# Kernel tuning notes

Measured on AMD Instinct MI355X. Metric: run time of the kernel, lower is better.

Reference implementation:

```python
"""Two layers of a hybrid diffusion / flow-matching backbone over latent tokens.

Inputs:
  x      (BATCH, SEQ, D_MODEL)     noisy latent tokens, flattened grid (row = t // GRID_W, col = t % GRID_W)
  c      (BATCH, D_MODEL)          per-sample conditioning vector (timestep + pooled condition)
  ctx    (BATCH, CTX_LEN, D_MODEL) context tokens, an un-noised prefix through the same trunk weights
  c_ctx  (D_MODEL,)                learned constant conditioning vector for context tokens
  + per-layer parameters stacked along a leading DEPTH axis.
Output:
  (BATCH, SEQ, D_MODEL) latent stream after the final RMSNorm.

Each layer: adaLN-modulated RMSNorm -> one combined input projection whose columns feed three
parallel token mixers (2-D Fourier mixing, 2-D neighbourhood attention with context keys,
chunked spatial-gating MLP) plus per-channel merge gates -> per-branch projections to D_MODEL,
sigmoid-gated sum, one output projection -> gated residual; then adaLN-modulated RMSNorm ->
gated MLP with a centred depthwise convolution -> gated residual.
"""
import jax, jax.numpy as jnp
from jax import lax
import numpy as np

D_MODEL = 2048
BATCH = 4
SEQ = 4096
DEPTH = 2

GRID_W = 64
CTX_LEN = 256
HEAD_DIM = 128
F_GROUPS = 4
F_W = F_GROUPS * HEAD_DIM
NA_HEADS = 8
NA_W = NA_HEADS * HEAD_DIM
NA_KH = 8
NA_KW = 16
C_GROUPS = 4
C_W = C_GROUPS * HEAD_DIM
CHUNK = 128
D_FF = 5632
CONV_W = 3
EPS = 1e-6
NEG_INF = -1e30

OFF_F = 0
OFF_Q = OFF_F + F_W
OFF_K = OFF_Q + NA_W
OFF_V = OFF_K + NA_W
OFF_C = OFF_V + NA_W
OFF_GATE = OFF_C + 2 * C_W
IN_W = OFF_GATE + 3 * D_MODEL


def rms_norm(x, w):
    x32 = x.astype(jnp.float32)
    y = x32 * lax.rsqrt(jnp.mean(x32 * x32, axis=-1, keepdims=True) + EPS)
    return (y * w.astype(jnp.float32)).astype(x.dtype)


def modulate(h, shift, scale):
    return h * (1 + scale) + shift


def split_proj(p):
    return (p[..., OFF_F:OFF_Q], p[..., OFF_Q:OFF_K], p[..., OFF_K:OFF_V],
            p[..., OFF_V:OFF_C], p[..., OFF_C:OFF_GATE], p[..., OFF_GATE:])


def fourier_mix(xf):
    b, n, _ = xf.shape
    xg = xf.astype(jnp.float32).reshape(b, n, F_GROUPS, HEAD_DIM)
    y = jnp.fft.fftn(xg, axes=(1, 3), norm="ortho").real
    return y.reshape(b, n, F_W).astype(xf.dtype)


def spatial_gating(z, norm_w, ws, bs):
    b, n, _ = z.shape
    z = jax.nn.gelu(z, approximate=False)
    u, v = jnp.split(z, 2, axis=-1)
    v32 = v.astype(jnp.float32).reshape(b, n, C_GROUPS, HEAD_DIM)
    v32 = (v32 - v32.mean(-1, keepdims=True)) * lax.rsqrt(v32.var(-1, keepdims=True) + EPS)
    vn = (v32.reshape(b, n, C_W) * norm_w.astype(jnp.float32)).astype(z.dtype)
    vc = vn.reshape(b, n // CHUNK, CHUNK, C_GROUPS, HEAD_DIM)
    sp = jnp.einsum('gij,bcjgd->bcigd', ws, vc) + bs.T[:, :, None]
    return u * sp.reshape(b, n, C_W)


def depthwise_conv(x, w, bias):
    n = x.shape[1]
    pad = CONV_W // 2
    xp = jnp.pad(x, ((0, 0), (pad, pad), (0, 0)))
    y = bias
    for tap in range(CONV_W):
        y = y + xp[:, tap:tap + n] * w[tap]
    return y


def conv_ffn(h, w_up, conv_w, conv_b, w_down):
    a, gv = jnp.split(h @ w_up, 2, axis=-1)
    a = depthwise_conv(a, conv_w, conv_b)
    return (jax.nn.silu(a) * gv) @ w_down


def context_attention(q, k, v):
    b, l, _ = q.shape
    qh = q.reshape(b, l, NA_HEADS, HEAD_DIM)
    kh = k.reshape(b, l, NA_HEADS, HEAD_DIM)
    vh = v.reshape(b, l, NA_HEADS, HEAD_DIM)
    s = jnp.einsum('bqhd,bkhd->bhqk', qh, kh, preferred_element_type=jnp.float32) * (HEAD_DIM ** -0.5)
    p = jax.nn.softmax(s, axis=-1).astype(v.dtype)
    return jnp.einsum('bhqk,bkhd->bqhd', p, vh).reshape(b, l, NA_W)


def neighborhood_attention(q, k, v, k_ctx, v_ctx, rpb):
    b, s, _ = q.shape
    rows = s // GRID_W
    kh = min(NA_KH, rows)
    scale = HEAD_DIM ** -0.5
    qg = q.reshape(b, rows, GRID_W, NA_HEADS, HEAD_DIM)
    kg = k.reshape(b, rows, GRID_W, NA_HEADS, HEAD_DIM)
    vg = v.reshape(b, rows, GRID_W, NA_HEADS, HEAD_DIM)
    kc = k_ctx.reshape(b, -1, NA_HEADS, HEAD_DIM)
    vc = v_ctx.reshape(b, -1, NA_HEADS, HEAD_DIM)
    cols = np.arange(GRID_W)
    c_start = np.clip(cols - NA_KW // 2, 0, GRID_W - NA_KW)
    col_in = (cols[None, :] >= c_start[:, None]) & (cols[None, :] < c_start[:, None] + NA_KW)
    dc_idx = np.clip(cols[None, :] - cols[:, None] + NA_KW - 1, 0, 2 * NA_KW - 2)

    def row_block(r):
        r_start = jnp.clip(r - kh // 2, 0, rows - kh)
        k_blk = lax.dynamic_slice_in_dim(kg, r_start, kh, axis=1)
        v_blk = lax.dynamic_slice_in_dim(vg, r_start, kh, axis=1)
        q_row = lax.dynamic_index_in_dim(qg, r, axis=1, keepdims=False)
        s_win = jnp.einsum('bqhd,bkwhd->bhqkw', q_row, k_blk,
                           preferred_element_type=jnp.float32) * scale
        dr_idx = r_start + jnp.arange(kh) - r + NA_KH - 1
        bias = rpb[:, dr_idx[None, :, None], dc_idx[:, None, :]]
        s_win = jnp.where(col_in[:, None, :], s_win + bias.astype(jnp.float32), NEG_INF)
        s_ctx = jnp.einsum('bqhd,blhd->bhql', q_row, kc,
                           preferred_element_type=jnp.float32) * scale
        scores = jnp.concatenate([s_win.reshape(b, NA_HEADS, GRID_W, kh * GRID_W), s_ctx], axis=-1)
        p = jax.nn.softmax(scores, axis=-1).astype(v.dtype)
        p_win = p[..., :kh * GRID_W].reshape(b, NA_HEADS, GRID_W, kh, GRID_W)
        p_ctx = p[..., kh * GRID_W:]
        return (jnp.einsum('bhqkw,bkwhd->bqhd', p_win, v_blk)
                + jnp.einsum('bhql,blhd->bqhd', p_ctx, vc))

    out = lax.map(row_block, jnp.arange(rows))
    return jnp.moveaxis(out, 0, 1).reshape(b, s, NA_W)


def gated_merge(f, att, z, gates, norm_w, ws, bs, w_f_out, w_na_out, w_c_out, w_o):
    a_f = fourier_mix(f) @ w_f_out
    a_na = att @ w_na_out
    a_c = spatial_gating(z, norm_w, ws, bs) @ w_c_out
    g_f, g_na, g_c = jnp.split(jax.nn.sigmoid(gates), 3, axis=-1)
    return (g_f * a_f + g_na * a_na + g_c * a_c) @ w_o


def setup_inputs(seed: int = 0) -> dict:
    key = jax.random.key(seed)
    ks = jax.random.split(key, 24)
    f32 = jnp.float32
    nrm = lambda k, shape, s: jax.random.normal(k, shape, f32) * s
    d = D_MODEL
    return {
        "x": nrm(ks[0], (BATCH, SEQ, d), 1.0),
        "c": nrm(ks[1], (BATCH, d), 1.0),
        "ctx": nrm(ks[2], (BATCH, CTX_LEN, d), 1.0),
        "c_ctx": nrm(ks[3], (d,), 1.0),
        "ada_w": nrm(ks[4], (DEPTH, d, 6 * d), 0.5 * d ** -0.5),
        "ada_b": nrm(ks[5], (DEPTH, 6 * d), 0.01),
        "norm1_w": 1.0 + nrm(ks[6], (DEPTH, d), 0.02),
        "norm2_w": 1.0 + nrm(ks[7], (DEPTH, d), 0.02),
        "w_in": nrm(ks[8], (DEPTH, d, IN_W), d ** -0.5),
        "na_rpb": nrm(ks[9], (DEPTH, NA_HEADS, 2 * NA_KH - 1, 2 * NA_KW - 1), 0.1),
        "gmlp_norm_w": 1.0 + nrm(ks[10], (DEPTH, C_W), 0.02),
        "gmlp_ws": nrm(ks[11], (DEPTH, C_GROUPS, CHUNK, CHUNK), CHUNK ** -0.5),
        "gmlp_bs": 1.0 + nrm(ks[12], (DEPTH, C_GROUPS, CHUNK), 0.02),
        "w_f_out": nrm(ks[13], (DEPTH, F_W, d), F_W ** -0.5),
        "w_na_out": nrm(ks[14], (DEPTH, NA_W, d), NA_W ** -0.5),
        "w_c_out": nrm(ks[15], (DEPTH, C_W, d), C_W ** -0.5),
        "w_o": nrm(ks[16], (DEPTH, d, d), d ** -0.5),
        "ffn_up": nrm(ks[17], (DEPTH, d, 2 * D_FF), d ** -0.5),
        "ffn_conv_w": nrm(ks[18], (DEPTH, CONV_W, D_FF), CONV_W ** -0.5),
        "ffn_conv_b": nrm(ks[19], (DEPTH, D_FF), 0.01),
        "ffn_down": nrm(ks[20], (DEPTH, D_FF, d), D_FF ** -0.5),
        "final_norm_w": 1.0 + nrm(ks[21], (d,), 0.02),
    }


def reference(x, c, ctx, c_ctx, ada_w, ada_b, norm1_w, norm2_w, w_in, na_rpb, gmlp_norm_w,
              gmlp_ws, gmlp_bs, w_f_out, w_na_out, w_c_out, w_o, ffn_up, ffn_conv_w, ffn_conv_b,
              ffn_down, final_norm_w):
    xc = ctx
    silu_c = jax.nn.silu(c)
    silu_cc = jax.nn.silu(c_ctx)
    for l in range(DEPTH):
        last = l == DEPTH - 1
        mod_lat = (silu_c @ ada_w[l] + ada_b[l])[:, None, :]
        mod_ctx = silu_cc @ ada_w[l] + ada_b[l]
        sh1, sc1, g1, sh2, sc2, g2 = jnp.split(mod_lat, 6, axis=-1)
        csh1, csc1, cg1, csh2, csc2, cg2 = jnp.split(mod_ctx, 6, axis=-1)
        mix_w = (gmlp_norm_w[l], gmlp_ws[l], gmlp_bs[l], w_f_out[l], w_na_out[l], w_c_out[l], w_o[l])
        ffn_w = (ffn_up[l], ffn_conv_w[l], ffn_conv_b[l], ffn_down[l])

        hc = modulate(rms_norm(xc, norm1_w[l]), csh1, csc1)
        if last:
            k_ctx, v_ctx = jnp.split(hc @ w_in[l][:, OFF_K:OFF_C], 2, axis=-1)
        else:
            f_c, q_c, k_ctx, v_ctx, z_c, gate_c = split_proj(hc @ w_in[l])
            att_c = context_attention(q_c, k_ctx, v_ctx)
            xc = xc + cg1 * gated_merge(f_c, att_c, z_c, gate_c, *mix_w)
            hc2 = modulate(rms_norm(xc, norm2_w[l]), csh2, csc2)
            xc = xc + cg2 * conv_ffn(hc2, *ffn_w)

        h = modulate(rms_norm(x, norm1_w[l]), sh1, sc1)
        f, q, k, v, z, gate = split_proj(h @ w_in[l])
        att = neighborhood_attention(q, k, v, k_ctx, v_ctx, na_rpb[l])
        x = x + g1 * gated_merge(f, att, z, gate, *mix_w)
        h2 = modulate(rms_norm(x, norm2_w[l]), sh2, sc2)
        x = x + g2 * conv_ffn(h2, *ffn_w)
    return rms_norm(x, final_norm_w)
```

## Files before the change

kernel.hip:

```cpp
#include <hip/hip_runtime.h>
#include <hip/hip_cooperative_groups.h>
#include <cstdio>
#include <cstdint>
namespace cg = cooperative_groups;

#define LAS __attribute__((address_space(3)))
typedef unsigned short bf16_t;
typedef short bf16x8 __attribute__((ext_vector_type(8)));
typedef float f32x4 __attribute__((ext_vector_type(4)));
typedef float f32x2 __attribute__((ext_vector_type(2)));
typedef unsigned u32x4 __attribute__((ext_vector_type(4)));
typedef unsigned u32x2 __attribute__((ext_vector_type(2)));

constexpr int DM = 2048, MLAT = 16384, MT = 17408;
constexpr int INW = 10752, DFF = 5632, UPW = 11264;
constexpr int OFF_Q = 512, OFF_K = 1536, OFF_V = 2560, OFF_C = 3584, OFF_G = 4608;
constexpr float EPS = 1e-6f;
constexpr size_t MiB = 1u << 20;
constexpr size_t WS_CTL = 0;
constexpr size_t CTL_ZERO_BYTES = 1 * MiB;
constexpr size_t WS_MODS = 4096;
constexpr size_t WS_BAR = 512 * 1024;
constexpr size_t WS_DFTD = 1 * MiB;
constexpr size_t WS_XC = 2 * MiB;
constexpr size_t WS_WIN = 10 * MiB;
constexpr size_t WS_WBR = 52 * MiB;
constexpr size_t WS_WO = 60 * MiB;
constexpr size_t WS_WUP = 68 * MiB;
constexpr size_t WS_WDN = 112 * MiB;
constexpr size_t WS_XN = 134 * MiB;
constexpr size_t WS_BIG = 202 * MiB;
constexpr size_t WS_HMID = 576 * MiB;
constexpr size_t WS_DFT = WS_HMID;
constexpr size_t WS_PQT = WS_HMID + 64 * MiB;
constexpr size_t WS_VT = WS_HMID + 96 * MiB;
constexpr size_t WS_DFTC = WS_HMID + 128 * MiB;
constexpr size_t WS_PQTC = WS_HMID + 132 * MiB;
constexpr size_t WS_VTC = WS_HMID + 164 * MiB;
constexpr size_t WS_TMP = WS_HMID;
constexpr size_t WS_END = 763 * MiB;
constexpr int LDS_BYTES = 147456;

#define LDS_WAIT() asm volatile("s_waitcnt lgkmcnt(0)" ::: "memory")
__device__ __forceinline__ unsigned cvt_pk_bf16(float lo, float hi) { unsigned r; asm volatile("v_cvt_pk_bf16_f32 %0, %1, %2" : "=v"(r) : "v"(lo), "v"(hi)); return r; }
__device__ __forceinline__ int fresh_lane() { unsigned z; asm volatile("v_mov_b32 %0, 0" : "=v"(z)); return (int)__builtin_amdgcn_mbcnt_hi(~0u, __builtin_amdgcn_mbcnt_lo(~0u, z)); }
__device__ __forceinline__ float bf2f(unsigned short b) { return __uint_as_float((unsigned)b << 16); }
__device__ __forceinline__ float bflo(unsigned w) { return __uint_as_float(w << 16); }
__device__ __forceinline__ float bfhi(unsigned w) { return __uint_as_float(w & 0xffff0000u); }
__device__ __forceinline__ float shx(float v, int o, int lane) { return __int_as_float(__builtin_amdgcn_ds_bpermute((lane ^ o) << 2, __float_as_int(v))); }
__device__ __forceinline__ float wave_sum(float v, int lane) {
#pragma unroll
    for (int o = 1; o < 64; o <<= 1) v += shx(v, o, lane);
    return v;
}
__device__ __forceinline__ float fsigmoid(float x) { return __builtin_amdgcn_rcpf(1.0f + __builtin_amdgcn_exp2f(-1.44269504089f * x)); }
__device__ __forceinline__ float fsilu(float x) { return x * fsigmoid(x); }
__device__ __forceinline__ f32x2 gelu_pk(f32x2 v) {
    const f32x2 av = __builtin_elementwise_abs(v), d = av * 0.2316418882f + 1.0f;
    f32x2 t; t.x = __builtin_amdgcn_rcpf(d.x); t.y = __builtin_amdgcn_rcpf(d.y);
    f32x2 q = t * 0.5307027145f + (-0.7265760135f); q = q * t + 0.7107068705f; q = q * t + (-0.142248368f); q = q * t + 0.127414796f; q = q * t;
    const f32x2 s = (v * v) * (-0.72134752044f);
    f32x2 e; e.x = __builtin_amdgcn_exp2f(s.x); e.y = __builtin_amdgcn_exp2f(s.y);
    const f32x2 m = v * (q * e), r = v - m;
    f32x2 o; o.x = v.x < 0.f ? m.x : r.x; o.y = v.y < 0.f ? m.y : r.y; return o;
}

namespace pg8 {
constexpr int BM = 256, BK = 64, HALF = 128, HTB = HALF * BK * 2, STAGE_BYTES = 8 * HTB, NXCD = 8, WGM = 8;
__host__ __device__ __forceinline__ int lds_byte(int r, int c) { const int st = (r >> 4) * 2 + (c >> 5), rr = r & 15, cc = c & 31, ob = rr * 64 + cc * 2; return st * 1024 + (ob ^ (((ob >> 9) & 1) << 5)); }
__host__ __device__ __forceinline__ void stage_rc(int b, int& R, int& C) { const int st = b / 1024, sb = b % 1024, swz = sb ^ (((sb >> 9) & 1) << 5); R = (st >> 1) * 16 + swz / 64; C = (st & 1) * 32 + (swz % 64) / 2; }
__host__ __device__ __forceinline__ int perm32(int rho) { const int n = rho >> 4, i = rho & 15; return 8 * (i >> 2) + 4 * n + (i & 3); }

struct Unit { const char* A; const char* B; int nt, pm, pn, aux; };

struct StaticOrder {
    int nM, nN, nwg, G, c;
    __device__ void init(int nM_, int nN_, int G_, int c_) { nM = nM_; nN = nN_; nwg = nM * nN; G = G_; c = c_; }
    __device__ bool next(int i, int& pm, int& pn) const {
        const long L = (long)i * G + c; if (L >= nwg) return false;
        int wgid = (int)L; { const int q = nwg / NXCD, r = nwg % NXCD, xcd = wgid % NXCD, off = wgid / NXCD; wgid = (xcd < r ? xcd * (q + 1) : r * (q + 1) + (xcd - r) * q) + off; }
        const int nig = WGM * nN, gid = wgid / nig, fm = gid * WGM, gsz = (nM - fm) < WGM ? (nM - fm) : WGM;
        pm = fm + ((wgid % nig) % gsz); pn = (wgid % nig) / gsz; return true;
    }
};

template <class Epi, class Sched>
__device__ __forceinline__ void gemm_phase(LAS unsigned char* lds, const int tid, const int lda, const int ldb, const Sched& S, const Epi& E) {
    const int wid = __builtin_amdgcn_readfirstlane(tid >> 6), lane = tid & 63, wr = wid >> 2, wc = wid & 3, fr = lane & 15, fq = lane >> 4;
    unsigned voffA[2], voffB[2];
#pragma unroll
    for (int i = 0; i < 2; ++i) { int R, C; stage_rc(tid * 16 + i * 8192, R, C); const int Rb = Epi::PERM ? ((R & ~31) + perm32(R & 31)) : R;
        voffA[i] = (unsigned)(R * lda + C) * 2u; voffB[i] = (unsigned)(Rb * ldb + C) * 2u; }
    const size_t kstep = (size_t)(BK * 2);
    const size_t hstepA = (size_t)HALF * lda * 2, hstepB = (size_t)HALF * ldb * 2;
    const unsigned ldsw = (unsigned)wid * 1024u;
    const int aoff = lds_byte(wr * 64 + fr, fq * 8), boff = lds_byte(wc * 32 + fr, fq * 8);
#define PG8_SA(b, h) (((b) * 2 + (h)) * HTB)
#define PG8_SB(b, h) ((4 + (b) * 2 + (h)) * HTB)
#define PG8_STAGE(bufoff, gbase, voff) do { _Pragma("unroll") for (int _i = 0; _i < 2; ++_i) \
        __builtin_amdgcn_global_load_lds((const unsigned*)((const char*)(gbase) + (voff)[_i]), (LAS unsigned*)(lds + (bufoff) + ldsw + _i * 8192), 16, 0, 0); } while (0)
#define PG8_LDA(dst, b, h) do { _Pragma("unroll") for (int m = 0; m < 4; ++m) _Pragma("unroll") for (int k = 0; k < 2; ++k) dst[m][k] = *(const LAS bf16x8*)(lds + PG8_SA(b, h) + aoff + m * 2048 + k * 1024); } while (0)
#define PG8_LDB(dst, b, h) do { _Pragma("unroll") for (int n = 0; n < 2; ++n) _Pragma("unroll") for (int k = 0; k < 2; ++k) dst[n][k] = *(const LAS bf16x8*)(lds + PG8_SB(b, h) + boff + n * 2048 + k * 1024); } while (0)
#define PG8_MMA(ai, bj, At, Bt) do { __builtin_amdgcn_s_setprio(1); _Pragma("unroll") for (int m = 0; m < 4; ++m) _Pragma("unroll") for (int n = 0; n < 2; ++n) _Pragma("unroll") for (int k = 0; k < 2; ++k) \
        acc[ai][bj][m][n] = __builtin_amdgcn_mfma_f32_16x16x32_bf16(Bt[n][k], At[m][k], acc[ai][bj][m][n], 0, 0, 0); __builtin_amdgcn_s_setprio(0); } while (0)
#define PG8_WAIT_V(n) asm volatile("s_waitcnt vmcnt(" #n ")" ::: "memory")
#define PG8_WAIT_L(n) asm volatile("s_waitcnt lgkmcnt(" #n ")" ::: "memory")
#define PG8_BAR __builtin_amdgcn_s_barrier()
#define PG8_SCHED __builtin_amdgcn_sched_barrier(0)
    Unit cur, nxt; int ui = 0;
    if (!S.next(0, cur)) return;
    f32x4 acc[2][2][4][2];
#pragma unroll
    for (int a = 0; a < 2; ++a)
#pragma unroll
        for (int b = 0; b < 2; ++b)
#pragma unroll
            for (int m = 0; m < 4; ++m)
#pragma unroll
                for (int n = 0; n < 2; ++n) acc[a][b][m][n] = (f32x4){0.f, 0.f, 0.f, 0.f};
    bf16x8 At[4][2], B0[2][2], B1[2][2];
    const char* cA = cur.A; const char* cB = cur.B;
    {
        PG8_STAGE(PG8_SB(0, 0), cB, voffB); PG8_STAGE(PG8_SB(0, 1), cB + hstepB, voffB); PG8_STAGE(PG8_SA(0, 0), cA, voffA); PG8_STAGE(PG8_SA(0, 1), cA + hstepA, voffA);
        if (wr == 1) PG8_BAR;
        PG8_WAIT_V(2); PG8_BAR;
        PG8_STAGE(PG8_SB(1, 0), cB + kstep, voffB); PG8_STAGE(PG8_SA(1, 0), cA + kstep, voffA); PG8_STAGE(PG8_SB(1, 1), cB + hstepB + kstep, voffB);
        PG8_WAIT_V(6); PG8_BAR;
    }
    for (;;) {
        const bool has_next = S.next(ui + 1, nxt);
        const char* nA = has_next ? nxt.A : cA; const char* nB = has_next ? nxt.B : cB;
        const int nt = cur.nt;
        for (int t = 0; t < nt; t += 2) {
            const bool last = (t == nt - 2);
            const char* a1 = cA + (size_t)(t + 1) * kstep;
            const char* a2 = last ? nA : cA + (size_t)(t + 2) * kstep; const char* b2 = last ? nB : cB + (size_t)(t + 2) * kstep;
            const char* a3 = a2 + kstep; const char* b3 = b2 + kstep;
            PG8_LDB(B0, 0, 0); PG8_LDB(B1, 0, 1); PG8_SCHED; PG8_LDA(At, 0, 0); PG8_STAGE(PG8_SA(1, 1), a1 + hstepA, voffA);
            PG8_WAIT_V(8); PG8_WAIT_L(0); PG8_BAR; PG8_MMA(0, 0, At, B0); PG8_MMA(0, 1, At, B1); PG8_BAR; PG8_SCHED;
            PG8_LDA(At, 0, 1); PG8_STAGE(PG8_SB(0, 0), b2, voffB); PG8_STAGE(PG8_SB(0, 1), b2 + hstepB, voffB); PG8_STAGE(PG8_SA(0, 0), a2, voffA);
            PG8_WAIT_V(8); PG8_WAIT_L(0); PG8_BAR; PG8_MMA(1, 0, At, B0); PG8_MMA(1, 1, At, B1); PG8_BAR; PG8_SCHED;
            PG8_LDB(B0, 1, 0); PG8_LDB(B1, 1, 1); PG8_SCHED; PG8_LDA(At, 1, 0); PG8_STAGE(PG8_SA(0, 1), a2 + hstepA, voffA);
            PG8_WAIT_V(8); PG8_WAIT_L(0); PG8_BAR; PG8_MMA(0, 0, At, B0); PG8_MMA(0, 1, At, B1); PG8_BAR; PG8_SCHED;
            PG8_LDA(At, 1, 1); PG8_STAGE(PG8_SB(1, 0), b3, voffB); PG8_STAGE(PG8_SB(1, 1), b3 + hstepB, voffB); PG8_STAGE(PG8_SA(1, 0), a3, voffA);
            PG8_WAIT_V(8); PG8_WAIT_L(0); PG8_BAR; PG8_MMA(1, 0, At, B0); PG8_MMA(1, 1, At, B1); PG8_BAR; PG8_SCHED;
        }
        if (wr == 0) PG8_BAR;
        E(acc, cur, wr, wc);
        if (!has_next) break;
#pragma unroll
        for (int a = 0; a < 2; ++a)
#pragma unroll
            for (int b = 0; b < 2; ++b)
#pragma unroll
                for (int m = 0; m < 4; ++m)
#pragma unroll
                    for (int n = 0; n < 2; ++n) acc[a][b][m][n] = (f32x4){0.f, 0.f, 0.f, 0.f};
        cur = nxt; cA = nA; cB = nB; ++ui;
        if (wr == 1) PG8_BAR;
    }
    PG8_WAIT_V(0);
    PG8_BAR;
#undef PG8_SA
#undef PG8_SB
#undef PG8_STAGE
#undef PG8_LDA
#undef PG8_LDB
#undef PG8_MMA
#undef PG8_WAIT_V
#undef PG8_WAIT_L
#undef PG8_BAR
#undef PG8_SCHED
}
}
using pg8::Unit;
typedef const f32x4 (&AccRef)[2][2][4][2];

struct SchedGrid {
    pg8::StaticOrder so; const char* A; const char* B; size_t tsA, tsB; int nt, nextra, ex_pm0, ex_pn0, ex_w;
    __device__ __forceinline__ bool next(int i, Unit& u) const {
        int pm, pn;
        if (!so.next(i, pm, pn)) { const long e = (long)i * so.G + so.c - so.nwg; if (e >= nextra) return false; pm = ex_pm0 + (int)e / ex_w; pn = ex_pn0 + (int)e % ex_w; }
        u.A = A + (size_t)pm * tsA; u.B = B + (size_t)pn * tsB; u.nt = nt; u.pm = pm; u.pn = pn; u.aux = 0; return true;
    }
};
struct SchedBranch {
    pg8::StaticOrder so; const char* proj; const char* wbr;
    __device__ __forceinline__ bool next(int i, Unit& u) const {
        int pm, pn; if (!so.next(i / 3, pm, pn)) return false;
        const int br = i % 3; const int acol = br == 0 ? 0 : (br == 1 ? OFF_Q : OFF_C), koff = br == 0 ? 0 : (br == 1 ? 512 : 1536);
        u.A = proj + ((size_t)pm * 256 * INW + acol) * 2; u.B = wbr + ((size_t)pn * 256 * DM + koff) * 2; u.nt = br == 1 ? 16 : 8; u.pm = pm; u.pn = pn; u.aux = br; return true;
    }
};
struct SchedF1 {
    const char* dftd; const char* proj; int G, c, nctx;
    __device__ __forceinline__ bool next(int i, Unit& u) const {
        const int L = i * G + c; { const char* ap = dftd; asm volatile("" : "+s"(ap)); u.A = ap; } u.nt = 2; u.pm = 0;
        if (L < 256) { const int b = L >> 6, g = (L >> 4) & 3, pn = L & 15; u.B = proj + ((size_t)(b * 4096 + pn * 256) * INW + g * 128) * 2; u.pn = pn; u.aux = b * 4 + g; return true; }
        const int e = L - 256; if (e >= nctx) return false;
        const int b = e >> 2, g = e & 3; u.B = proj + ((size_t)(MLAT + b * 256) * INW + g * 128) * 2; u.pn = 0; u.aux = 16 + b * 4 + g; return true;
    }
};
struct SchedF2 {
    const char* dft; const char* pqt; const char* dftc; const char* pqtc; int G, c, nctx;
    __device__ __forceinline__ bool next(int i, Unit& u) const {
        const int L = i * G + c;
        if (L < 128) { const int b = L >> 5, pm = (L >> 1) & 15, pn = L & 1; u.A = dft + (size_t)pm * 256 * 8192 * 2; u.B = pqt + (size_t)(b * 512 + pn * 256) * 8192 * 2; u.nt = 128; u.pm = pm; u.pn = pn; u.aux = b; return true; }
        const int e = L - 128; if (e >= nctx) return false;
        const int b = e >> 1, pn = e & 1; u.A = dftc; u.B = pqtc + (size_t)(b * 512 + pn * 256) * 8192 * 2; u.nt = 8; u.pm = 0; u.pn = pn; u.aux = 4 + b; return true;
    }
};

struct EpiInProj {
    static constexpr bool PERM = true;
    bf16_t* proj; bf16_t* vt; bf16_t* vtc;
    __device__ __forceinline__ void operator()(AccRef acc, const Unit& u, int wr, int wc) const {
        const int ln_ = fresh_lane(), fr = ln_ & 15, fq = ln_ >> 4;
        const int pm = u.pm, pn = u.pn; const int row0 = pm * 256 + wr * 64 + fr, col0 = pn * 256 + wc * 32 + 8 * fq;
        if (pn >= 10 && pn < 14) {
            const int vc0 = col0 - OFF_V;
#pragma unroll
            for (int ai = 0; ai < 2; ++ai)
#pragma unroll
                for (int m = 0; m < 4; ++m) {
                    const int row = row0 + ai * 128 + m * 16; bf16_t* dst; size_t stride;
                    if (pm < 64) { const int b = pm >> 4; dst = vt + (size_t)b * 1024 * 4096 + (row - b * 4096); stride = 4096; }
                    else { const int b = pm - 64; dst = vtc + (size_t)b * 1024 * 256 + (row - MLAT - b * 256); stride = 256; }
#pragma unroll
                    for (int bj = 0; bj < 2; ++bj)
#pragma unroll
                        for (int n = 0; n < 2; ++n) { const f32x4 v = acc[ai][bj][m][n]; const unsigned w0 = cvt_pk_bf16(v[0], v[1]), w1 = cvt_pk_bf16(v[2], v[3]);
                            bf16_t* d = dst + (size_t)(vc0 + bj * 128 + n * 4) * stride;
                            d[0] = (bf16_t)(w0 & 0xffffu); d[stride] = (bf16_t)(w0 >> 16); d[2 * stride] = (bf16_t)(w1 & 0xffffu); d[3 * stride] = (bf16_t)(w1 >> 16); }
                }
            return;
        }
        const int act = pn < 14 ? 0 : (pn < 18 ? 1 : 2); const float sc = (pn >= 2 && pn < 6) ? 0.08838834764831845f : 1.0f;
#pragma unroll
        for (int ai = 0; ai < 2; ++ai)
#pragma unroll
            for (int m = 0; m < 4; ++m) { bf16_t* rowp = proj + (size_t)(row0 + ai * 128 + m * 16) * INW + col0;
#pragma unroll
                for (int bj = 0; bj < 2; ++bj) { f32x4 v0 = acc[ai][bj][m][0], v1 = acc[ai][bj][m][1];
                    if (act == 1) { f32x2 a = gelu_pk((f32x2){v0[0], v0[1]}), b = gelu_pk((f32x2){v0[2], v0[3]}), c = gelu_pk((f32x2){v1[0], v1[1]}), d = gelu_pk((f32x2){v1[2], v1[3]});
                        v0 = (f32x4){a.x, a.y, b.x, b.y}; v1 = (f32x4){c.x, c.y, d.x, d.y}; }
                    else if (act == 2) { v0 = (f32x4){fsigmoid(v0[0]), fsigmoid(v0[1]), fsigmoid(v0[2]), fsigmoid(v0[3])}; v1 = (f32x4){fsigmoid(v1[0]), fsigmoid(v1[1]), fsigmoid(v1[2]), fsigmoid(v1[3])}; }
                    else { v0 = v0 * sc; v1 = v1 * sc; }
                    u32x4 w; w.x = cvt_pk_bf16(v0[0], v0[1]); w.y = cvt_pk_bf16(v0[2], v0[3]); w.z = cvt_pk_bf16(v1[0], v1[1]); w.w = cvt_pk_bf16(v1[2], v1[3]);
                    *(u32x4*)(rowp + bj * 128) = w; } }
    }
};
struct EpiPlain {
    static constexpr bool PERM = true;
    bf16_t* out; int ld;
    __device__ __forceinline__ void operator()(AccRef acc, const Unit& u, int wr, int wc) const {
        const int ln_ = fresh_lane(), fr = ln_ & 15, fq = ln_ >> 4;
        const int row0 = u.pm * 256 + wr * 64 + fr, col0 = u.pn * 256 + wc * 32 + 8 * fq;
#pragma unroll
        for (int ai = 0; ai < 2; ++ai)
#pragma unroll
            for (int m = 0; m < 4; ++m) { bf16_t* rowp = out + (size_t)(row0 + ai * 128 + m * 16) * ld + col0;
#pragma unroll
                for (int bj = 0; bj < 2; ++bj) { const f32x4 v0 = acc[ai][bj][m][0], v1 = acc[ai][bj][m][1];
                    u32x4 w; w.x = cvt_pk_bf16(v0[0], v0[1]); w.y = cvt_pk_bf16(v0[2], v0[3]); w.z = cvt_pk_bf16(v1[0], v1[1]); w.w = cvt_pk_bf16(v1[2], v1[3]);
                    *(u32x4*)(rowp + bj * 128) = w; } }
    }
};
struct EpiF1 {
    static constexpr bool PERM = true;
    bf16_t* pqt; bf16_t* pqtc;
    __device__ __forceinline__ void operator()(AccRef acc, const Unit& u, int wr, int wc) const {
        const int ln_ = fresh_lane(), fr = ln_ & 15, fq = ln_ >> 4;
        const int aux = u.aux; const bool isc = aux >= 16; const int bg = aux & 15, b = bg >> 2, g = bg & 3;
        bf16_t* base = (isc ? pqtc : pqt) + (size_t)(b * 512 + g * 128) * 8192; const int half = isc ? 256 : 4096;
        const int n0 = u.pn * 256 + wc * 32 + 8 * fq;
#pragma unroll
        for (int ai = 0; ai < 2; ++ai)
#pragma unroll
            for (int m = 0; m < 4; ++m) { bf16_t* rowp = base + (size_t)(wr * 64 + m * 16 + fr) * 8192 + ai * half + n0;
#pragma unroll
                for (int bj = 0; bj < 2; ++bj) { const f32x4 v0 = acc[ai][bj][m][0], v1 = acc[ai][bj][m][1];
                    u32x4 w; w.x = cvt_pk_bf16(v0[0], v0[1]); w.y = cvt_pk_bf16(v0[2], v0[3]); w.z = cvt_pk_bf16(v1[0], v1[1]); w.w = cvt_pk_bf16(v1[2], v1[3]);
                    *(u32x4*)(rowp + bj * 128) = w; } }
    }
};
struct EpiF2 {
    static constexpr bool PERM = true;
    bf16_t* proj;
    __device__ __forceinline__ void operator()(AccRef acc, const Unit& u, int wr, int wc) const {
        const int ln_ = fresh_lane(), fr = ln_ & 15, fq = ln_ >> 4;
        const int aux = u.aux; const bool isc = aux >= 4; const int rowbase = isc ? MLAT + (aux - 4) * 256 : aux * 4096;
        const float sc = isc ? 0.005524271728019903f : 0.0013810679320049757f;
        const int row0 = rowbase + u.pm * 256 + wr * 64 + fr, col0 = u.pn * 256 + wc * 32 + 8 * fq;
#pragma unroll
        for (int ai = 0; ai < 2; ++ai)
#pragma unroll
            for (int m = 0; m < 4; ++m) { bf16_t* rowp = proj + (size_t)(row0 + ai * 128 + m * 16) * INW + col0;
#pragma unroll
                for (int bj = 0; bj < 2; ++bj) { const f32x4 v0 = acc[ai][bj][m][0] * sc, v1 = acc[ai][bj][m][1] * sc;
                    u32x4 w; w.x = cvt_pk_bf16(v0[0], v0[1]); w.y = cvt_pk_bf16(v0[2], v0[3]); w.z = cvt_pk_bf16(v1[0], v1[1]); w.w = cvt_pk_bf16(v1[2], v1[3]);
                    *(u32x4*)(rowp + bj * 128) = w; } }
    }
};
struct EpiBranch {
    static constexpr bool PERM = false;
    const bf16_t* proj; float* tmp; bf16_t* merged;
    __device__ __forceinline__ void operator()(AccRef acc, const Unit& u, int wr, int wc) const {
        const int ln_ = fresh_lane(), fr = ln_ & 15, fq = ln_ >> 4;
        const int br = u.aux; const int col0 = u.pn * 256 + wc * 32 + 4 * fq;
#pragma unroll
        for (int ai = 0; ai < 2; ++ai)
#pragma unroll
            for (int m = 0; m < 4; ++m) { const size_t row = (size_t)(u.pm * 256 + ai * 128 + wr * 64 + m * 16 + fr);
#pragma unroll
                for (int bj = 0; bj < 2; ++bj)
#pragma unroll
                    for (int n = 0; n < 2; ++n) { const int col = col0 + bj * 128 + n * 16;
                        const u32x2 gw = *(const u32x2*)(proj + row * INW + OFF_G + br * DM + col);
                        f32x4 v = acc[ai][bj][m][n] * (f32x4){bflo(gw.x), bfhi(gw.x), bflo(gw.y), bfhi(gw.y)};
                        float* tp = tmp + row * DM + col;
                        if (br == 0) { *(f32x4*)tp = v; }
                        else if (br == 1) { *(f32x4*)tp = *(const f32x4*)tp + v; }
                        else { v = v + *(const f32x4*)tp; u32x2 w; w.x = cvt_pk_bf16(v[0], v[1]); w.y = cvt_pk_bf16(v[2], v[3]); *(u32x2*)(merged + row * DM + col) = w; } } }
    }
};
struct EpiResid {
    static constexpr bool PERM = false;
    const float* src_lat; const float* src_ctx; float* dst_lat; float* dst_ctx; const float* gate;
    __device__ __forceinline__ void operator()(AccRef acc, const Unit& u, int wr, int wc) const {
        const int ln_ = fresh_lane(), fr = ln_ & 15, fq = ln_ >> 4;
        const int pm = u.pm; const int b = pm < 64 ? (pm >> 4) : 4; const float* g = gate + (size_t)b * 12288; const int col0 = u.pn * 256 + wc * 32 + 4 * fq;
        const float* s0 = pm < 64 ? src_lat + (size_t)pm * 256 * DM : src_ctx + (size_t)(pm - 64) * 256 * DM;
        float* d0 = pm < 64 ? dst_lat + (size_t)pm * 256 * DM : dst_ctx + (size_t)(pm - 64) * 256 * DM;
        f32x4 gv[2][2];
#pragma unroll
        for (int bj = 0; bj < 2; ++bj)
#pragma unroll
            for (int n = 0; n < 2; ++n) gv[bj][n] = *(const f32x4*)(g + col0 + bj * 128 + n * 16);
#pragma unroll
        for (int ai = 0; ai < 2; ++ai)
#pragma unroll
            for (int m = 0; m < 4; ++m) { const size_t ro = (size_t)(ai * 128 + wr * 64 + m * 16 + fr) * DM;
#pragma unroll
                for (int bj = 0; bj < 2; ++bj)
#pragma unroll
                    for (int n = 0; n < 2; ++n) { const int col = col0 + bj * 128 + n * 16;
                        *(f32x4*)(d0 + ro + col) = *(const f32x4*)(s0 + ro + col) + gv[bj][n] * acc[ai][bj][m][n]; } }
    }
};

struct Args { const float* in[22]; float* out; unsigned char* ws; int ph_lo, ph_hi; };

__device__ __forceinline__ void transpose_item(const float* W, int N, bf16_t* WT, int ldk, int koff, LAS float* scr, int item, int lane) {
    const int nblk = N / 32, kb = item / nblk, nb = item % nblk, k0 = 64 * kb, n0 = 32 * nb;
#pragma unroll 8
    for (int i = 0; i < 32; ++i) { const int kk = 2 * i + (lane >> 5); scr[kk * 33 + (lane & 31)] = W[(size_t)(k0 + kk) * N + n0 + (lane & 31)]; }
    LDS_WAIT(); asm volatile("" ::: "memory");
    const int c = lane & 7;
#pragma unroll
    for (int j = 0; j < 4; ++j) { const int n = (lane >> 3) + 8 * j; const LAS float* s = scr + (8 * c) * 33 + n;
        u32x4 o; o.x = cvt_pk_bf16(s[0 * 33], s[1 * 33]); o.y = cvt_pk_bf16(s[2 * 33], s[3 * 33]); o.z = cvt_pk_bf16(s[4 * 33], s[5 * 33]); o.w = cvt_pk_bf16(s[6 * 33], s[7 * 33]);
        *(u32x4*)(WT + (size_t)(n0 + n) * ldk + koff + k0 + 8 * c) = o; }
    LDS_WAIT(); asm volatile("" ::: "memory");
}
__device__ __forceinline__ void convert_weights(const Args& a, int l, LAS float* scr, int gw, int NGW, int lane) {
    unsigned char* ws = a.ws;
    const float* w_in = a.in[8] + (size_t)l * DM * INW; const float* w_f = a.in[13] + (size_t)l * 512 * DM; const float* w_na = a.in[14] + (size_t)l * 1024 * DM;
    const float* w_c = a.in[15] + (size_t)l * 512 * DM; const float* w_o = a.in[16] + (size_t)l * DM * DM; const float* w_up = a.in[17] + (size_t)l * DM * UPW; const float* w_dn = a.in[20] + (size_t)l * DFF * DM;
    constexpr int I_IN = 32 * 336, I_F = 8 * 64, I_NA = 16 * 64, I_C = 8 * 64, I_O = 32 * 64, I_UP = 32 * 352, I_DN = 88 * 64;
    constexpr int NITEMS = I_IN + I_F + I_NA + I_C + I_O + I_UP + I_DN;
    for (int it = gw; it < NITEMS; it += NGW) {
        int r = it;
        if (r < I_IN) { transpose_item(w_in, INW, (bf16_t*)(ws + WS_WIN), DM, 0, scr, r, lane); continue; } r -= I_IN;
        if (r < I_F) { transpose_item(w_f, DM, (bf16_t*)(ws + WS_WBR), DM, 0, scr, r, lane); continue; } r -= I_F;
        if (r < I_NA) { transpose_item(w_na, DM, (bf16_t*)(ws + WS_WBR), DM, 512, scr, r, lane); continue; } r -= I_NA;
        if (r < I_C) { transpose_item(w_c, DM, (bf16_t*)(ws + WS_WBR), DM, 1536, scr, r, lane); continue; } r -= I_C;
        if (r < I_O) { transpose_item(w_o, DM, (bf16_t*)(ws + WS_WO), DM, 0, scr, r, lane); continue; } r -= I_O;
        if (r < I_UP) { transpose_item(w_up, UPW, (bf16_t*)(ws + WS_WUP), DM, 0, scr, r, lane); continue; } r -= I_UP;
        transpose_item(w_dn, DM, (bf16_t*)(ws + WS_WDN), DFF, 0, scr, r, lane);
    }
}
__device__ __forceinline__ void dft_tables(unsigned char* ws, const LAS float* lut, int gw, int NGW, int lane) {
    bf16_t* dft = (bf16_t*)(ws + WS_DFT); bf16_t* dftc = (bf16_t*)(ws + WS_DFTC);
    for (int it = gw; it < 4096 + 256; it += NGW) {
        if (it < 4096) { const int k = it;
            for (int i = 0; i < 16; ++i) { const int n0 = (i * 64 + lane) * 8; const int nn = n0 & 4095, sh = n0 >= 4096 ? 1024 : 0; float v[8];
#pragma unroll
                for (int e = 0; e < 8; ++e) v[e] = lut[((k * (nn + e)) + sh) & 4095];
                u32x4 w; w.x = cvt_pk_bf16(v[0], v[1]); w.y = cvt_pk_bf16(v[2], v[3]); w.z = cvt_pk_bf16(v[4], v[5]); w.w = cvt_pk_bf16(v[6], v[7]);
                *(u32x4*)(dft + (size_t)k * 8192 + n0) = w; }
        } else { const int k = it - 4096; const int n0 = lane * 8; const int nn = n0 & 255, sh = n0 >= 256 ? 1024 : 0; float v[8];
#pragma unroll
            for (int e = 0; e < 8; ++e) v[e] = lut[((((k * (nn + e)) & 255) * 16) + sh) & 4095];
            u32x4 w; w.x = cvt_pk_bf16(v[0], v[1]); w.y = cvt_pk_bf16(v[2], v[3]); w.z = cvt_pk_bf16(v[4], v[5]); w.w = cvt_pk_bf16(v[6], v[7]);
            *(u32x4*)(dftc + (size_t)k * 8192 + n0) = w; }
    }
}
__device__ __forceinline__ void mods_items(const Args& a, int gw, int NGW, int lane) {
    float* mods = (float*)(a.ws + WS_MODS);
    for (int it = gw; it < 768; it += NGW) {
        const int l = it / 384, rem = it % 384, cch = rem >> 3, kp = rem & 7; const int col = cch * 256 + lane * 4, k0 = kp * 256;
        float sv[5][4];
#pragma unroll
        for (int r = 0; r < 5; ++r)
#pragma unroll
            for (int i = 0; i < 4; ++i) { const int k = k0 + lane + 64 * i; const float cv = r < 4 ? a.in[1][r * DM + k] : a.in[3][k]; sv[r][i] = fsilu(cv); }
        f32x4 acc[5];
#pragma unroll
        for (int r = 0; r < 5; ++r) acc[r] = (f32x4){0.f, 0.f, 0.f, 0.f};
        const float* wbase = a.in[4] + ((size_t)l * DM + k0) * 12288 + col;
#pragma unroll
        for (int i = 0; i < 4; ++i) {
#pragma unroll 8
            for (int ll = 0; ll < 64; ++ll) { const f32x4 w = *(const f32x4*)(wbase + (size_t)(i * 64 + ll) * 12288);
#pragma unroll
                for (int r = 0; r < 5; ++r) { const float s = __int_as_float(__builtin_amdgcn_readlane(__float_as_int(sv[r][i]), ll)); acc[r] += w * s; } }
        }
        if (kp == 0) { const f32x4 bv = *(const f32x4*)(a.in[5] + (size_t)l * 12288 + col);
#pragma unroll
            for (int r = 0; r < 5; ++r) acc[r] += bv; }
#pragma unroll
        for (int r = 0; r < 5; ++r) { float* d = mods + ((size_t)l * 5 + r) * 12288 + col; atomicAdd(d, acc[r][0]); atomicAdd(d + 1, acc[r][1]); atomicAdd(d + 2, acc[r][2]); atomicAdd(d + 3, acc[r][3]); }
    }
}
__device__ __forceinline__ void norm_rows(const float* xlat, const float* xctx, const float* w, const float* mods_l, int shoff, int scoff, bf16_t* XN, int nrows, int gw, int NGW, int lane) {
    for (int row = gw; row < nrows; row += NGW) {
        const float* xr = row < MLAT ? xlat + (size_t)row * DM : xctx + (size_t)(row - MLAT) * DM; const int b = row < MLAT ? (row >> 12) : 4;
        const float* sh = mods_l + (size_t)b * 12288 + shoff; const float* sc = mods_l + (size_t)b * 12288 + scoff;
        f32x4 v[8]; float ss = 0.f;
#pragma unroll
        for (int j = 0; j < 8; ++j) { v[j] = *(const f32x4*)(xr + 4 * lane + 256 * j); ss += (v[j][0] * v[j][0] + v[j][1] * v[j][1]) + (v[j][2] * v[j][2] + v[j][3] * v[j][3]); }
        const float rstd = rsqrtf(wave_sum(ss, lane) * (1.0f / DM) + EPS);
#pragma unroll
        for (int j = 0; j < 8; ++j) { const int col = 4 * lane + 256 * j; const f32x4 wv = *(const f32x4*)(w + col), scv = *(const f32x4*)(sc + col), shv = *(const f32x4*)(sh + col);
            const f32x4 o = (v[j] * rstd * wv) * (scv + 1.0f) + shv; u32x2 pk; pk.x = cvt_pk_bf16(o[0], o[1]); pk.y = cvt_pk_bf16(o[2], o[3]);
            *(u32x2*)(XN + (size_t)row * DM + col) = pk; }
    }
}
__device__ __forceinline__ void final_norm(float* x, const float* w, int gw, int NGW, int lane) {
    for (int row = gw; row < MLAT; row += NGW) { float* xr = x + (size_t)row * DM; f32x4 v[8]; float ss = 0.f;
#pragma unroll
        for (int j = 0; j < 8; ++j) { v[j] = *(const f32x4*)(xr + 4 * lane + 256 * j); ss += (v[j][0] * v[j][0] + v[j][1] * v[j][1]) + (v[j][2] * v[j][2] + v[j][3] * v[j][3]); }
        const float rstd = rsqrtf(wave_sum(ss, lane) * (1.0f / DM) + EPS);
#pragma unroll
        for (int j = 0; j < 8; ++j) { const int col = 4 * lane + 256 * j; *(f32x4*)(xr + col) = v[j] * rstd * *(const f32x4*)(w + col); } }
}
__device__ __forceinline__ void sgu_unit(bf16_t* proj, int row0, int g, const float* nw, const float* wsg, const float* bsg, LAS unsigned char* lds, int tid) {
    LAS bf16_t* vnt = (LAS bf16_t*)lds;
    const int lane = tid & 63, wid = tid >> 6, fr = lane & 15, fq = lane >> 4;
    {
        const int j = tid >> 2, q = tid & 3; const bf16_t* src = proj + (size_t)(row0 + j) * INW + OFF_C + 512 + g * 128 + q * 32;
        float v[32];
#pragma unroll
        for (int i = 0; i < 4; ++i) { const u32x4 w = *(const u32x4*)(src + 8 * i);
            v[8 * i + 0] = bflo(w.x); v[8 * i + 1] = bfhi(w.x); v[8 * i + 2] = bflo(w.y); v[8 * i + 3] = bfhi(w.y); v[8 * i + 4] = bflo(w.z); v[8 * i + 5] = bfhi(w.z); v[8 * i + 6] = bflo(w.w); v[8 * i + 7] = bfhi(w.w); }
        float s = 0.f;
#pragma unroll
        for (int e = 0; e < 32; ++e) s += v[e];
        s += shx(s, 1, lane); s += shx(s, 2, lane); const float mean = s * (1.0f / 128.0f);
        float qv = 0.f;
#pragma unroll
        for (int e = 0; e < 32; ++e) { v[e] -= mean; qv += v[e] * v[e]; }
        qv += shx(qv, 1, lane); qv += shx(qv, 2, lane); const float rstd = rsqrtf(qv * (1.0f / 128.0f) + EPS);
#pragma unroll
        for (int e = 0; e < 32; e += 2) { const int d = q * 32 + e; const unsigned w = cvt_pk_bf16(v[e] * rstd * nw[g * 128 + d], v[e + 1] * rstd * nw[g * 128 + d + 1]);
            vnt[d * 136 + j] = (bf16_t)(w & 0xffffu); vnt[(d + 1) * 136 + j] = (bf16_t)(w >> 16); }
    }
    __syncthreads();
    {
        const int i = 16 * wid + fr;
        bf16x8 wf[4];
#pragma unroll
        for (int ks = 0; ks < 4; ++ks) { const float* wp = wsg + (size_t)i * 128 + 32 * ks + 8 * fq; const f32x4 a = *(const f32x4*)wp, b = *(const f32x4*)(wp + 4);
            u32x4 w; w.x = cvt_pk_bf16(a[0], a[1]); w.y = cvt_pk_bf16(a[2], a[3]); w.z = cvt_pk_bf16(b[0], b[1]); w.w = cvt_pk_bf16(b[2], b[3]); wf[ks] = __builtin_bit_cast(bf16x8, w); }
        const float bias = bsg[i];
        bf16_t* up = proj + (size_t)(row0 + i) * INW + OFF_C + g * 128 + 4 * fq;
#pragma unroll
        for (int nt = 0; nt < 8; ++nt) { f32x4 acc = (f32x4){0.f, 0.f, 0.f, 0.f};
#pragma unroll
            for (int ks = 0; ks < 4; ++ks) { const bf16x8 af = *(const LAS bf16x8*)((const LAS unsigned char*)vnt + (16 * nt + fr) * 272 + (32 * ks + 8 * fq) * 2);
                acc = __builtin_amdgcn_mfma_f32_16x16x32_bf16(af, wf[ks], acc, 0, 0, 0); }
            const u32x2 uw = *(const u32x2*)(up + 16 * nt); u32x2 o;
            o.x = cvt_pk_bf16(bflo(uw.x) * (acc[0] + bias), bfhi(uw.x) * (acc[1] + bias)); o.y = cvt_pk_bf16(bflo(uw.y) * (acc[2] + bias), bfhi(uw.y) * (acc[3] + bias));
            *(u32x2*)(up + 16 * nt) = o; }
    }
    __syncthreads();
}
template <bool LAT>
__device__ __forceinline__ void attn_task(bf16_t* proj, const bf16_t* vt, const bf16_t* vtc, const float* rpb, int t, int lane) {
    constexpr int NCH = LAT ? 16 : 8, WCH = LAT ? 8 : 0;
    const int fr = lane & 15, fq = lane >> 4;
    int b, h, r = 0, cgp = 0, qrow;
    if (LAT) { cgp = t & 3; r = (t >> 2) & 63; h = (t >> 8) & 7; b = t >> 11; qrow = b * 4096 + r * 64 + cgp * 16 + fr; }
    else { const int qg = t & 15; h = (t >> 4) & 7; b = t >> 7; qrow = MLAT + b * 256 + qg * 16 + fr; }
    bf16_t* qp = proj + (size_t)qrow * INW + OFF_Q + h * 128;
    bf16x8 qf[4];
#pragma unroll
    for (int ks = 0; ks < 4; ++ks) qf[ks] = *(const bf16x8*)(qp + ks * 32 + fq * 8);
    const int rs = r < 4 ? 0 : (r > 60 ? 56 : r - 4);
    const int cb = cgp == 0 ? 0 : (cgp == 1 ? 8 : (cgp == 2 ? 24 : 32));
    float S[NCH][8];
    const int kap = 8 * (fr >> 2) + (fr & 3);
    const bf16_t* kbase = proj + OFF_K + h * 128 + fq * 8;
    bf16x8 kf[2][8];
#define ATT_LOADK(buf, c) do { _Pragma("unroll") for (int tt = 0; tt < 2; ++tt) { \
        const int krow = ((c) < WCH) ? (b * 4096 + (rs + (c)) * 64 + cb + kap + 4 * tt) : (MLAT + b * 256 + 32 * ((c) - WCH) + kap + 4 * tt); \
        const bf16_t* kp = kbase + (size_t)krow * INW; \
        _Pragma("unroll") for (int ks = 0; ks < 4; ++ks) kf[buf][tt * 4 + ks] = *(const bf16x8*)(kp + ks * 32); } } while (0)
    ATT_LOADK(0, 0);
#pragma unroll
    for (int c = 0; c < NCH; ++c) {
        if (c + 1 < NCH) ATT_LOADK((c + 1) & 1, c + 1);
        __builtin_amdgcn_sched_barrier(0);
#pragma unroll
        for (int tt = 0; tt < 2; ++tt) {
            f32x4 acc = (f32x4){0.f, 0.f, 0.f, 0.f};
#pragma unroll
            for (int ks = 0; ks < 4; ++ks) acc = __builtin_amdgcn_mfma_f32_16x16x32_bf16(kf[c & 1][tt * 4 + ks], qf[ks], acc, 0, 0, 0);
            S[c][4 * tt + 0] = acc[0]; S[c][4 * tt + 1] = acc[1]; S[c][4 * tt + 2] = acc[2]; S[c][4 * tt + 3] = acc[3];
        }
        __builtin_amdgcn_sched_barrier(0);
    }
#undef ATT_LOADK
    if (LAT) {
        const int qc = cgp * 16 + fr; const int cs = qc < 8 ? 0 : (qc > 56 ? 48 : qc - 8);
#pragma unroll
        for (int c = 0; c < WCH; ++c) { const int dr = rs + c - r + 7; const float* rp = rpb + (h * 15 + dr) * 31;
#pragma unroll
            for (int jj = 0; jj < 8; ++jj) { const int kc = cb + 8 * fq + jj; const bool valid = (kc >= cs) && (kc < cs + 16); int dc = kc - qc + 15; dc = dc < 0 ? 0 : (dc > 30 ? 30 : dc);
                const float bias = rp[dc]; S[c][jj] = valid ? S[c][jj] + bias : -1e30f; } }
    }
    float mx = -3.0e38f;
#pragma unroll
    for (int c = 0; c < NCH; ++c)
#pragma unroll
        for (int jj = 0; jj < 8; ++jj) mx = fmaxf(mx, S[c][jj]);
    mx = fmaxf(mx, shx(mx, 16, lane)); mx = fmaxf(mx, shx(mx, 32, lane));
    float sum = 0.f; bf16x8 pf[NCH];
#pragma unroll
    for (int c = 0; c < NCH; ++c) { float p[8];
#pragma unroll
        for (int jj = 0; jj < 8; ++jj) { p[jj] = __builtin_amdgcn_exp2f((S[c][jj] - mx) * 1.44269504089f); sum += p[jj]; }
        u32x4 w; w.x = cvt_pk_bf16(p[0], p[1]); w.y = cvt_pk_bf16(p[2], p[3]); w.z = cvt_pk_bf16(p[4], p[5]); w.w = cvt_pk_bf16(p[6], p[7]); pf[c] = __builtin_bit_cast(bf16x8, w); }
    sum += shx(sum, 16, lane); sum += shx(sum, 32, lane);
    const float inv = 1.0f / sum;
    const bf16_t* vlat = vt + ((size_t)(b * 1024 + h * 128 + fr)) * 4096 + cb + 8 * fq;
    const bf16_t* vctx = vtc + ((size_t)(b * 1024 + h * 128 + fr)) * 256 + 8 * fq;
    constexpr int NBH = NCH / 8, NQ = 8 * NBH;
    bf16x8 vf[2][8];
#define ATT_LOADV(buf, q) do { const int dt_ = (q) / NBH, hb_ = (q) % NBH; _Pragma("unroll") for (int i = 0; i < 8; ++i) { const int c_ = hb_ * 8 + i; \
        const bf16_t* vp = (c_ < WCH) ? (vlat + (size_t)dt_ * 16 * 4096 + (rs + c_) * 64) : (vctx + (size_t)dt_ * 16 * 256 + 32 * (c_ - WCH)); \
        vf[buf][i] = *(const bf16x8*)vp; } } while (0)
    ATT_LOADV(0, 0);
    f32x4 oacc = (f32x4){0.f, 0.f, 0.f, 0.f};
#pragma unroll
    for (int q = 0; q < NQ; ++q) {
        if (q + 1 < NQ) ATT_LOADV((q + 1) & 1, q + 1);
        __builtin_amdgcn_sched_barrier(0);
        const int dt = q / NBH, hb = q % NBH;
        if (hb == 0) oacc = (f32x4){0.f, 0.f, 0.f, 0.f};
#pragma unroll
        for (int i = 0; i < 8; ++i) oacc = __builtin_amdgcn_mfma_f32_16x16x32_bf16(vf[q & 1][i], pf[hb * 8 + i], oacc, 0, 0, 0);
        if (hb == NBH - 1) { u32x2 o; o.x = cvt_pk_bf16(oacc[0] * inv, oacc[1] * inv); o.y = cvt_pk_bf16(oacc[2] * inv, oacc[3] * inv);
            *(u32x2*)(qp + dt * 16 + 4 * fq) = o; }
        __builtin_amdgcn_sched_barrier(0);
    }
#undef ATT_LOADV
}
__device__ __forceinline__ void conv_items(const bf16_t* up, bf16_t* hmid, const float* cw, const float* cbias, int nrows, int gtid, int NT) {
    const int nitems = (nrows / 16) * 704;
    for (int it = gtid; it < nitems; it += NT) {
        const int cg8 = it % 704, rb = it / 704; const int row0 = rb * 16, ch = cg8 * 8;
        const int seqlen = row0 < MLAT ? 4096 : 256; const int ts = (row0 < MLAT ? row0 : row0 - MLAT) & (seqlen - 1);
        float w0[8], w1[8], w2[8], bb[8];
#pragma unroll
        for (int e = 0; e < 8; ++e) { w0[e] = cw[ch + e]; w1[e] = cw[DFF + ch + e]; w2[e] = cw[2 * DFF + ch + e]; bb[e] = cbias[ch + e]; }
        const bf16_t* ap = up + (size_t)row0 * UPW + ch; const bf16_t* gp = ap + DFF; bf16_t* hp = hmid + (size_t)row0 * DFF + ch;
        u32x4 prev = (u32x4){0u, 0u, 0u, 0u}; if (ts > 0) prev = *(const u32x4*)(ap - UPW);
        u32x4 cur = *(const u32x4*)ap;
        for (int i = 0; i < 16; ++i) {
            u32x4 nxt = (u32x4){0u, 0u, 0u, 0u}; if (i < 15 || ts + 16 < seqlen) nxt = *(const u32x4*)(ap + (size_t)(i + 1) * UPW);
            const u32x4 gw = *(const u32x4*)(gp + (size_t)i * UPW);
            float o[8];
#pragma unroll
            for (int e = 0; e < 4; ++e) {
                const float y0 = bb[2 * e] + w0[2 * e] * bflo(prev[e]) + w1[2 * e] * bflo(cur[e]) + w2[2 * e] * bflo(nxt[e]);
                const float y1 = bb[2 * e + 1] + w0[2 * e + 1] * bfhi(prev[e]) + w1[2 * e + 1] * bfhi(cur[e]) + w2[2 * e + 1] * bfhi(nxt[e]);
                o[2 * e] = fsilu(y0) * bflo(gw[e]); o[2 * e + 1] = fsilu(y1) * bfhi(gw[e]); }
            u32x4 w; w.x = cvt_pk_bf16(o[0], o[1]); w.y = cvt_pk_bf16(o[2], o[3]); w.z = cvt_pk_bf16(o[4], o[5]); w.w = cvt_pk_bf16(o[6], o[7]);
            *(u32x4*)(hp + (size_t)i * DFF) = w;
            prev = cur; cur = nxt;
        }
    }
}


#define XB_TMO      128
#define XB_XCNT(j)  (256  + 64 * (j))
#define XB_XSUB(j)  (1280 + 64 * (j))
#define XB_XGEN(j)  (2304 + 64 * (j))
#define XB_TOP      3328
#define XB_TOPGEN   3392
#define XCD_BAR_WORDS 3456
#define XB_SPIN_CAP (1u << 18)
__device__ __forceinline__ unsigned xb_ld(unsigned* p)              { return __hip_atomic_load(p, __ATOMIC_RELAXED, __HIP_MEMORY_SCOPE_AGENT); }
__device__ __forceinline__ unsigned xb_add(unsigned* p, unsigned v) { return __hip_atomic_fetch_add(p, v, __ATOMIC_RELAXED, __HIP_MEMORY_SCOPE_AGENT); }
__device__ __forceinline__ unsigned xb_xcc_id() { return (unsigned)__builtin_amdgcn_s_getreg((3 << 11) | 20) & 0xFu; }
#define XB_SPIN(cond, bar) do { unsigned _sp = 0; while (cond) { __builtin_amdgcn_s_sleep(1); \
    if ((++_sp & 255u) == 0u) { if (xb_ld(&(bar)[XB_TMO])) break; if (_sp > XB_SPIN_CAP) { atomicAdd(&(bar)[XB_TMO], 1u); break; } } } } while (0)
struct XcdBarrier { unsigned* bar; unsigned x; volatile LAS unsigned* st; };
__device__ __forceinline__ XcdBarrier xcd_barrier_post(unsigned* bar, volatile LAS unsigned* st) {
    XcdBarrier b; b.bar = bar; b.x = xb_xcc_id(); b.st = st;
    if (threadIdx.x == 0) (void)xb_add(&bar[XB_XCNT(b.x)], 1u);
    return b;
}
__device__ __forceinline__ void xcd_barrier_complete(unsigned* bar, unsigned x, unsigned& nloc, unsigned& nx) {
    const unsigned G = gridDim.x * gridDim.y * gridDim.z;
    unsigned sum, cnt, mine, sp = 0u;
    for (;;) {
        sum = 0u; cnt = 0u; mine = 0u;
#pragma unroll
        for (unsigned j = 0; j < 16; ++j) { const unsigned c = xb_ld(&bar[XB_XCNT(j)]); sum += c; cnt += (c > 0u) ? 1u : 0u; mine = (j == x) ? c : mine; }
        if (sum == G) break;
        __builtin_amdgcn_s_sleep(1);
        if ((++sp & 255u) == 0u) { if (xb_ld(&bar[XB_TMO])) break; if (sp > XB_SPIN_CAP) { atomicAdd(&bar[XB_TMO], 1u); break; } }
    }
    nloc = mine > 0u ? mine : 1u; nx = cnt > 0u ? cnt : 1u;
}
__device__ __forceinline__ void xcd_barrier(const XcdBarrier& b) {
    asm volatile("s_waitcnt vmcnt(0)" ::: "memory");
    __syncthreads();
    if (threadIdx.x == 0) {
        unsigned* bar = b.bar;
        __builtin_amdgcn_s_waitcnt(0);
        unsigned nloc = b.st[0], nx = b.st[1];
        if (nloc == 0u) { xcd_barrier_complete(bar, b.x, nloc, nx); b.st[0] = nloc; b.st[1] = nx; }
        const unsigned old = xb_add(&bar[XB_XSUB(b.x)], 1u);
        const unsigned gen = old / nloc;
        if (old + 1u == (gen + 1u) * nloc) {
            __builtin_amdgcn_fence(__ATOMIC_RELEASE, "agent");
            asm volatile("s_waitcnt vmcnt(0)" ::: "memory");
            const unsigned og = xb_add(&bar[XB_TOP], 1u);
            const unsigned tg = og / nx;
            if (og + 1u == (tg + 1u) * nx) xb_add(&bar[XB_TOPGEN], 1u);
            else XB_SPIN(xb_ld(&bar[XB_TOPGEN]) == tg, bar);
            __builtin_amdgcn_fence(__ATOMIC_ACQUIRE, "agent");
            xb_add(&bar[XB_XGEN(b.x)], 1u);
            asm volatile("s_waitcnt vmcnt(0)" ::: "memory");
        } else {
            XB_SPIN(xb_ld(&bar[XB_XGEN(b.x)]) == gen, bar);
            __builtin_amdgcn_fence(__ATOMIC_ACQUIRE, "agent");
            asm volatile("s_waitcnt vmcnt(0)" ::: "memory");
        }
    }
    __syncthreads();
}
constexpr int NPHASE = 22;
__global__ void __launch_bounds__(512, 2) mega(Args a) {
    extern __shared__ __attribute__((aligned(16))) unsigned char lds_raw[];
    LAS unsigned char* lds = (LAS unsigned char*)lds_raw;
    cg::grid_group grid = cg::this_grid();
    const int G = gridDim.x, cu = blockIdx.x, NGW = G * 8, wave = __builtin_amdgcn_readfirstlane((int)threadIdx.x >> 6);
    unsigned char* ws = a.ws;
    unsigned* ctl = (unsigned*)(ws + WS_CTL);
    bf16_t* PROJ = (bf16_t*)(ws + WS_BIG); bf16_t* XN = (bf16_t*)(ws + WS_XN); bf16_t* HMID = (bf16_t*)(ws + WS_HMID);
    float* XC = (float*)(ws + WS_XC); float* mods = (float*)(ws + WS_MODS);
    bf16_t* VT = (bf16_t*)(ws + WS_VT); bf16_t* VTC = (bf16_t*)(ws + WS_VTC);

    volatile LAS unsigned* xst = (volatile LAS unsigned*)(lds + 143360);
    if (threadIdx.x < 4) xst[threadIdx.x] = 0u;
    __syncthreads();
    const XcdBarrier xbar = xcd_barrier_post((unsigned*)(ws + WS_BAR), xst);

    for (int p = a.ph_lo; p < a.ph_hi; ++p) {
        if (p > a.ph_lo) { if (p == 1) grid.sync(); else xcd_barrier(xbar); }
        const int lane = fresh_lane();
        const int tid = wave * 64 + lane, gw = cu * 8 + wave;
        if (p == 0) {
            LAS float* lut = (LAS float*)(lds + 72 * 1024);
            for (int i = tid; i < 4096; i += 512) lut[i] = cospif((float)i * (1.0f / 2048.0f));
            __syncthreads();
            if (cu == 0) { bf16_t* dd = (bf16_t*)(ws + WS_DFTD);
                for (int e = tid; e < 256 * 128; e += 512) { const int row = e >> 7, d = e & 127, j = row & 127; const float ang = (float)((j * d) & 127) * (1.0f / 64.0f);
                    const float v = row < 128 ? cospif(ang) : sinpif(ang); dd[e] = (bf16_t)(cvt_pk_bf16(v, 0.f) & 0xffffu); } }
            mods_items(a, gw, NGW, lane);
            convert_weights(a, 0, (LAS float*)(lds + wave * 8704), gw, NGW, lane);
            dft_tables(ws, lut, gw, NGW, lane);
            continue;
        }
        if (p == NPHASE - 1) { final_norm(a.out, a.in[21], gw, NGW, lane); continue; }
        const int l = (p - 1) / 10, s = (p - 1) % 10;
        const float* mods_l = mods + (size_t)l * 5 * 12288;
        const float* xlat = (l == 0) ? a.in[0] : a.out; const float* xctx = (l == 0) ? a.in[2] : XC;
        const int nMall = (l == 0) ? 68 : 64;
        switch (s) {
        case 0: {
            if (l == 1) { LAS float* lut = (LAS float*)(lds + 72 * 1024);
                for (int i = tid; i < 4096; i += 512) lut[i] = cospif((float)i * (1.0f / 2048.0f));
                __syncthreads();
                convert_weights(a, 1, (LAS float*)(lds + wave * 8704), gw, NGW, lane);
                dft_tables(ws, lut, gw, NGW, lane); }
            norm_rows(xlat, xctx, a.in[6] + (size_t)l * DM, mods_l, 0, 2048, XN, MT, gw, NGW, lane);
        } break;
        case 1: {
            SchedGrid S; S.so.init(nMall, 42, G, cu); S.A = (const char*)XN; S.B = (const char*)(ws + WS_WIN); S.tsA = (size_t)256 * DM * 2; S.tsB = (size_t)256 * DM * 2; S.nt = 32;
            S.nextra = (l == 0) ? 0 : 32; S.ex_pm0 = 64; S.ex_pn0 = 6; S.ex_w = 8;
            EpiInProj E{PROJ, VT, VTC};
            pg8::gemm_phase<EpiInProj, SchedGrid>(lds, tid, DM, DM, S, E);
        } break;
        case 2: {
            SchedF1 S{(const char*)(ws + WS_DFTD), (const char*)PROJ, G, cu, (l == 0) ? 16 : 0};
            EpiF1 E{(bf16_t*)(ws + WS_PQT), (bf16_t*)(ws + WS_PQTC)};
            pg8::gemm_phase<EpiF1, SchedF1>(lds, tid, 128, INW, S, E);
            __syncthreads();
            const int tid2 = wave * 64 + fresh_lane();
            const int nun = 512 + ((l == 0) ? 32 : 0);
            for (int u = cu; u < nun; u += G) { int row0, g;
                if (u < 512) { const int b = u >> 7, ch = (u >> 2) & 31; g = u & 3; row0 = b * 4096 + ch * 128; }
                else { const int e = u - 512; const int b = e >> 3, ch = (e >> 2) & 1; g = e & 3; row0 = MLAT + b * 256 + ch * 128; }
                sgu_unit(PROJ, row0, g, a.in[10] + (size_t)l * 512, a.in[11] + ((size_t)l * 4 + g) * 128 * 128, a.in[12] + ((size_t)l * 4 + g) * 128, lds, tid2); }
        } break;
        case 3: {
            SchedF2 S{(const char*)(ws + WS_DFT), (const char*)(ws + WS_PQT), (const char*)(ws + WS_DFTC), (const char*)(ws + WS_PQTC), G, cu, (l == 0) ? 8 : 0};
            EpiF2 E{PROJ};
            pg8::gemm_phase<EpiF2, SchedF2>(lds, tid, 8192, 8192, S, E);
            const int lane2 = fresh_lane();
            const int ntask = 8192 + ((l == 0) ? 512 : 0); unsigned* cnt = ctl + 64 * l; const float* rpb = a.in[9] + (size_t)l * 8 * 15 * 31;
            for (;;) { int t = 0; if (lane2 == 0) t = (int)atomicAdd(cnt, 1u); t = __builtin_amdgcn_readfirstlane(t); if (t >= ntask) break;
                if (t < 8192) attn_task<true>(PROJ, VT, VTC, rpb, t, lane2); else attn_task<false>(PROJ, VT, VTC, rpb, t - 8192, lane2); }
        } break;
        case 4: {
            SchedBranch S; S.so.init(nMall, 8, G, cu); S.proj = (const char*)PROJ; S.wbr = (const char*)(ws + WS_WBR);
            EpiBranch E{PROJ, (float*)(ws + WS_TMP), XN};
            pg8::gemm_phase<EpiBranch, SchedBranch>(lds, tid, INW, DM, S, E);
        } break;
        case 5: {
            SchedGrid S; S.so.init(nMall, 8, G, cu); S.A = (const char*)XN; S.B = (const char*)(ws + WS_WO); S.tsA = (size_t)256 * DM * 2; S.tsB = (size_t)256 * DM * 2; S.nt = 32; S.nextra = 0; S.ex_pm0 = 0; S.ex_pn0 = 0; S.ex_w = 1;
            EpiResid E{xlat, xctx, a.out, XC, mods_l + 4096};
            pg8::gemm_phase<EpiResid, SchedGrid>(lds, tid, DM, DM, S, E);
        } break;
        case 6: {
            norm_rows(a.out, XC, a.in[7] + (size_t)l * DM, mods_l, 6144, 8192, XN, nMall * 256, gw, NGW, lane);
        } break;
        case 7: {
            SchedGrid S; S.so.init(nMall, 44, G, cu); S.A = (const char*)XN; S.B = (const char*)(ws + WS_WUP); S.tsA = (size_t)256 * DM * 2; S.tsB = (size_t)256 * DM * 2; S.nt = 32; S.nextra = 0; S.ex_pm0 = 0; S.ex_pn0 = 0; S.ex_w = 1;
            EpiPlain E{PROJ, UPW};
            pg8::gemm_phase<EpiPlain, SchedGrid>(lds, tid, DM, DM, S, E);
        } break;
        case 8: {
            conv_items(PROJ, HMID, a.in[18] + (size_t)l * 3 * DFF, a.in[19] + (size_t)l * DFF, nMall * 256, cu * 512 + tid, G * 512);
        } break;
        case 9: {
            SchedGrid S; S.so.init(nMall, 8, G, cu); S.A = (const char*)HMID; S.B = (const char*)(ws + WS_WDN); S.tsA = (size_t)256 * DFF * 2; S.tsB = (size_t)256 * DFF * 2; S.nt = 88; S.nextra = 0; S.ex_pm0 = 0; S.ex_pn0 = 0; S.ex_w = 1;
            EpiResid E{a.out, XC, a.out, XC, mods_l + 10240};
            pg8::gemm_phase<EpiResid, SchedGrid>(lds, tid, DFF, DFF, S, E);
        } break;
        }
    }
}

extern "C" void kernel_launch(void* const* d_in, const int* in_sizes, int n_in, void* d_out, int out_size, void* d_ws, size_t ws_size, hipStream_t stream) {
    static int grid = 0;
    if (grid == 0) {
        if (n_in != 22 || ws_size < WS_END) { fprintf(stderr, "kernel_launch: unexpected n_in %d / ws_size %zu (need %zu)\n", n_in, ws_size, (size_t)WS_END); grid = -1; return; }
        int dev = 0, cus = 0, per_cu = 0;
        hipGetDevice(&dev); hipDeviceGetAttribute(&cus, hipDeviceAttributeMultiprocessorCount, dev);
        if (hipFuncSetAttribute((const void*)mega, hipFuncAttributeMaxDynamicSharedMemorySize, LDS_BYTES) != hipSuccess) { fprintf(stderr, "kernel_launch: hipFuncSetAttribute failed\n"); grid = -1; return; }
        hipOccupancyMaxActiveBlocksPerMultiprocessor(&per_cu, (const void*)mega, 512, LDS_BYTES);
        (void)hipGetLastError();
        if (per_cu < 1) fprintf(stderr, "kernel_launch: occupancy query says %d blocks/CU\n", per_cu);
        grid = cus > 0 ? cus : 256;
    }
    if (grid < 0) return;
    hipMemsetAsync((char*)d_ws + WS_CTL, 0, CTL_ZERO_BYTES, stream);
    Args a{};
    for (int i = 0; i < 22; ++i) a.in[i] = (const float*)d_in[i];
    a.out = (float*)d_out; a.ws = (unsigned char*)d_ws; a.ph_lo = 0; a.ph_hi = NPHASE;
    void* args[] = {&a};
    hipError_t e = hipLaunchCooperativeKernel((const void*)mega, dim3(grid), dim3(512), args, LDS_BYTES, stream);
    if (e != hipSuccess) fprintf(stderr, "kernel_launch: cooperative launch failed: %s (grid %d)\n", hipGetErrorString(e), grid);
}
```

Baseline: 6.101 ms.

## Factor 2-D DFT into row/column GEMMs, split attention, split-K context GEMMs

```diff
diff --git a/kernel.hip b/kernel.hip
--- a/kernel.hip
+++ b/kernel.hip
@@ -31,8 +31,10 @@
 constexpr size_t WS_XN = 134 * MiB;
 constexpr size_t WS_BIG = 202 * MiB;
 constexpr size_t WS_HMID = 576 * MiB;
-constexpr size_t WS_DFT = WS_HMID;
-constexpr size_t WS_PQT = WS_HMID + 64 * MiB;
+constexpr size_t WS_ZBUF = WS_HMID;
+constexpr size_t WS_TT = WS_HMID + 32 * MiB;
+constexpr size_t WS_MA = WS_HMID + 36 * MiB;
+constexpr size_t WS_U = WS_HMID + 64 * MiB;
 constexpr size_t WS_VT = WS_HMID + 96 * MiB;
 constexpr size_t WS_DFTC = WS_HMID + 128 * MiB;
 constexpr size_t WS_PQTC = WS_HMID + 132 * MiB;
@@ -90,9 +92,9 @@
     unsigned voffA[2], voffB[2];
 #pragma unroll
     for (int i = 0; i < 2; ++i) { int R, C; stage_rc(tid * 16 + i * 8192, R, C); const int Rb = Epi::PERM ? ((R & ~31) + perm32(R & 31)) : R;
-        voffA[i] = (unsigned)(R * lda + C) * 2u; voffB[i] = (unsigned)(Rb * ldb + C) * 2u; }
+        voffA[i] = (unsigned)(R * lda + C) * 2u; voffB[i] = (unsigned)(Sched::brow(Rb) * ldb + C) * 2u; }
     const size_t kstep = (size_t)(BK * 2);
-    const size_t hstepA = (size_t)HALF * lda * 2, hstepB = (size_t)HALF * ldb * 2;
+    const size_t hstepA = (size_t)HALF * lda * 2, hstepB = (size_t)Sched::BH * ldb * 2;
     const unsigned ldsw = (unsigned)wid * 1024u;
     const int aoff = lds_byte(wr * 64 + fr, fq * 8), boff = lds_byte(wc * 32 + fr, fq * 8);
 #define PG8_SA(b, h) (((b) * 2 + (h)) * HTB)
@@ -148,6 +150,7 @@
         if (wr == 0) PG8_BAR;
         E(acc, cur, wr, wc);
         if (!has_next) break;
+        if (!Epi::CHAIN || cur.aux == 2) {
 #pragma unroll
         for (int a = 0; a < 2; ++a)
 #pragma unroll
@@ -156,6 +159,7 @@
                 for (int m = 0; m < 4; ++m)
 #pragma unroll
                     for (int n = 0; n < 2; ++n) acc[a][b][m][n] = (f32x4){0.f, 0.f, 0.f, 0.f};
+        }
         cur = nxt; cA = nA; cB = nB; ++ui;
         if (wr == 1) PG8_BAR;
     }
@@ -177,14 +181,17 @@
 typedef const f32x4 (&AccRef)[2][2][4][2];
 
 struct SchedGrid {
-    pg8::StaticOrder so; const char* A; const char* B; size_t tsA, tsB; int nt, nextra, ex_pm0, ex_pn0, ex_w;
+    static __device__ __forceinline__ int brow(int r) { return r; } static constexpr int BH = 128;
+    pg8::StaticOrder so; const char* A; const char* B; size_t tsA, tsB; int nt, nextra, ex_pm0, ex_pn0, ex_w, ex_ks;
     __device__ __forceinline__ bool next(int i, Unit& u) const {
-        int pm, pn;
-        if (!so.next(i, pm, pn)) { const long e = (long)i * so.G + so.c - so.nwg; if (e >= nextra) return false; pm = ex_pm0 + (int)e / ex_w; pn = ex_pn0 + (int)e % ex_w; }
-        u.A = A + (size_t)pm * tsA; u.B = B + (size_t)pn * tsB; u.nt = nt; u.pm = pm; u.pn = pn; u.aux = 0; return true;
+        int pm, pn; int kp = 0, ntu = nt, aux = 0;
+        if (!so.next(i, pm, pn)) { const long e = (long)i * so.G + so.c - so.nwg; if (e >= nextra) return false; const int te = (int)e / ex_ks; kp = (int)e % ex_ks; ntu = nt / ex_ks; aux = ex_ks > 1 ? 1 : 0;
+            pm = ex_pm0 + te / ex_w; pn = ex_pn0 + te % ex_w; }
+        u.A = A + (size_t)pm * tsA + (size_t)kp * ntu * 128; u.B = B + (size_t)pn * tsB + (size_t)kp * ntu * 128; u.nt = ntu; u.pm = pm; u.pn = pn; u.aux = aux; return true;
     }
 };
 struct SchedBranch {
+    static __device__ __forceinline__ int brow(int r) { return r; } static constexpr int BH = 128;
     pg8::StaticOrder so; const char* proj; const char* wbr;
     __device__ __forceinline__ bool next(int i, Unit& u) const {
         int pm, pn; if (!so.next(i / 3, pm, pn)) return false;
@@ -192,27 +199,51 @@
         u.A = proj + ((size_t)pm * 256 * INW + acol) * 2; u.B = wbr + ((size_t)pn * 256 * DM + koff) * 2; u.nt = br == 1 ? 16 : 8; u.pm = pm; u.pn = pn; u.aux = br; return true;
     }
 };
+struct SchedF1L {
+    static __device__ __forceinline__ int brow(int r) { return (r >> 6) + 64 * (r & 63); } static constexpr int BH = 2;
+    const char* dftd; const char* proj; int G, c;
+    __device__ __forceinline__ bool next(int i, Unit& u) const {
+        const int L = i * G + c; if (L >= 256) return false;
+        { const char* ap = dftd; asm volatile("" : "+s"(ap)); u.A = ap; } u.nt = 2; u.pm = 0;
+        const int b = L >> 6, g = (L >> 4) & 3, pn = L & 15; u.B = proj + ((size_t)(b * 4096 + 4 * pn) * INW + g * 128) * 2; u.pn = pn; u.aux = b * 4 + g; return true;
+    }
+};
 struct SchedF1 {
+    static __device__ __forceinline__ int brow(int r) { return r; } static constexpr int BH = 128;
     const char* dftd; const char* proj; int G, c, nctx;
     __device__ __forceinline__ bool next(int i, Unit& u) const {
-        const int L = i * G + c; { const char* ap = dftd; asm volatile("" : "+s"(ap)); u.A = ap; } u.nt = 2; u.pm = 0;
-        if (L < 256) { const int b = L >> 6, g = (L >> 4) & 3, pn = L & 15; u.B = proj + ((size_t)(b * 4096 + pn * 256) * INW + g * 128) * 2; u.pn = pn; u.aux = b * 4 + g; return true; }
-        const int e = L - 256; if (e >= nctx) return false;
+        const int e = i * G + c; if (e >= nctx) return false;
+        { const char* ap = dftd; asm volatile("" : "+s"(ap)); u.A = ap; } u.nt = 2; u.pm = 0;
         const int b = e >> 2, g = e & 3; u.B = proj + ((size_t)(MLAT + b * 256) * INW + g * 128) * 2; u.pn = 0; u.aux = 16 + b * 4 + g; return true;
     }
 };
 struct SchedF2 {
-    const char* dft; const char* pqt; const char* dftc; const char* pqtc; int G, c, nctx;
+    static __device__ __forceinline__ int brow(int r) { return r; } static constexpr int BH = 128;
+    const char* dftc; const char* pqtc; int G, c, nctx;
     __device__ __forceinline__ bool next(int i, Unit& u) const {
-        const int L = i * G + c;
-        if (L < 128) { const int b = L >> 5, pm = (L >> 1) & 15, pn = L & 1; u.A = dft + (size_t)pm * 256 * 8192 * 2; u.B = pqt + (size_t)(b * 512 + pn * 256) * 8192 * 2; u.nt = 128; u.pm = pm; u.pn = pn; u.aux = b; return true; }
-        const int e = L - 128; if (e >= nctx) return false;
-        const int b = e >> 1, pn = e & 1; u.A = dftc; u.B = pqtc + (size_t)(b * 512 + pn * 256) * 8192 * 2; u.nt = 8; u.pm = 0; u.pn = pn; u.aux = 4 + b; return true;
+        const int e = i * G + c; if (e >= nctx) return false;
+        const int b = e >> 1, pn = e & 1; { const char* ap = dftc; asm volatile("" : "+s"(ap)); u.A = ap; } u.B = pqtc + (size_t)(b * 512 + pn * 256) * 8192 * 2; u.nt = 8; u.pm = 0; u.pn = pn; u.aux = 4 + b; return true;
+    }
+};
+struct SchedFA {
+    static __device__ __forceinline__ int brow(int r) { return r; } static constexpr int BH = 128;
+    const char* ma; const char* ub; int G, c;
+    __device__ __forceinline__ bool next(int i, Unit& u) const {
+        const int L = i * G + c; if (L >= 512) return false;
+        { const char* ap = ma; asm volatile("" : "+s"(ap)); u.A = ap; } u.B = ub + (size_t)L * 256 * 128 * 2; u.nt = 2; u.pm = 0; u.pn = L; u.aux = 0; return true;
+    }
+};
+struct SchedFB {
+    static __device__ __forceinline__ int brow(int r) { return r; } static constexpr int BH = 128;
+    const char* tt; const char* zb; int G, c;
+    __device__ __forceinline__ bool next(int i, Unit& u) const {
+        const int L = i * G + c; if (L >= 512) return false;
+        const int k2 = L >> 3, pn = L & 7; u.A = tt + (size_t)k2 * 256 * 128 * 2; u.B = zb + ((size_t)k2 * 2048 + pn * 256) * 128 * 2; u.nt = 2; u.pm = 0; u.pn = pn; u.aux = k2; return true;
     }
 };
 
 struct EpiInProj {
-    static constexpr bool PERM = true;
+    static constexpr bool PERM = true, CHAIN = false;
     bf16_t* proj; bf16_t* vt; bf16_t* vtc;
     __device__ __forceinline__ void operator()(AccRef acc, const Unit& u, int wr, int wc) const {
         const int ln_ = fresh_lane(), fr = ln_ & 15, fq = ln_ >> 4;
@@ -251,7 +282,7 @@
     }
 };
 struct EpiPlain {
-    static constexpr bool PERM = true;
+    static constexpr bool PERM = true, CHAIN = false;
     bf16_t* out; int ld;
     __device__ __forceinline__ void operator()(AccRef acc, const Unit& u, int wr, int wc) const {
         const int ln_ = fresh_lane(), fr = ln_ & 15, fq = ln_ >> 4;
@@ -267,7 +298,7 @@
     }
 };
 struct EpiF1 {
-    static constexpr bool PERM = true;
+    static constexpr bool PERM = true, CHAIN = false;
     bf16_t* pqt; bf16_t* pqtc;
     __device__ __forceinline__ void operator()(AccRef acc, const Unit& u, int wr, int wc) const {
         const int ln_ = fresh_lane(), fr = ln_ & 15, fq = ln_ >> 4;
@@ -284,8 +315,58 @@
                     *(u32x4*)(rowp + bj * 128) = w; } }
     }
 };
+struct EpiF1L {
+    static constexpr bool PERM = true, CHAIN = false;
+    bf16_t* ub;
+    __device__ __forceinline__ void operator()(AccRef acc, const Unit& u, int wr, int wc) const {
+        const int ln_ = fresh_lane(), fr = ln_ & 15, fq = ln_ >> 4;
+        const int b = u.aux >> 2, g = u.aux & 3;
+#pragma unroll
+        for (int ai = 0; ai < 2; ++ai)
+#pragma unroll
+            for (int m = 0; m < 4; ++m) { const int ch = b * 512 + g * 128 + wr * 64 + m * 16 + fr;
+#pragma unroll
+                for (int bj = 0; bj < 2; ++bj) { const int n1 = 4 * u.pn + 2 * bj + (wc >> 1), n2 = 32 * (wc & 1) + 8 * fq;
+                    const f32x4 v0 = acc[ai][bj][m][0], v1 = acc[ai][bj][m][1];
+                    u32x4 w; w.x = cvt_pk_bf16(v0[0], v0[1]); w.y = cvt_pk_bf16(v0[2], v0[3]); w.z = cvt_pk_bf16(v1[0], v1[1]); w.w = cvt_pk_bf16(v1[2], v1[3]);
+                    *(u32x4*)(ub + ((size_t)ch * 64 + n1) * 128 + ai * 64 + n2) = w; } }
+    }
+};
+struct EpiFA {
+    static constexpr bool PERM = true, CHAIN = false;
+    bf16_t* zb;
+    __device__ __forceinline__ void operator()(AccRef acc, const Unit& u, int wr, int wc) const {
+        if (wr != 0) return;
+        const int ln_ = fresh_lane(), fr = ln_ & 15, fq = ln_ >> 4;
+#pragma unroll
+        for (int ai = 0; ai < 2; ++ai)
+#pragma unroll
+            for (int m = 0; m < 4; ++m) { const int k2 = m * 16 + fr;
+#pragma unroll
+                for (int bj = 0; bj < 2; ++bj) { const int bc = u.pn * 4 + 2 * bj + (wc >> 1), n1 = 32 * (wc & 1) + 8 * fq;
+                    const f32x4 v0 = acc[ai][bj][m][0], v1 = acc[ai][bj][m][1];
+                    u32x4 w; w.x = cvt_pk_bf16(v0[0], v0[1]); w.y = cvt_pk_bf16(v0[2], v0[3]); w.z = cvt_pk_bf16(v1[0], v1[1]); w.w = cvt_pk_bf16(v1[2], v1[3]);
+                    *(u32x4*)(zb + ((size_t)k2 * 2048 + bc) * 128 + ai * 64 + n1) = w; } }
+    }
+};
+struct EpiFB {
+    static constexpr bool PERM = true, CHAIN = false;
+    bf16_t* proj;
+    __device__ __forceinline__ void operator()(AccRef acc, const Unit& u, int wr, int wc) const {
+        if (wr != 0) return;
+        const int ln_ = fresh_lane(), fr = ln_ & 15, fq = ln_ >> 4;
+        const float sc = 0.0013810679320049757f; const int k2 = u.aux;
+#pragma unroll
+        for (int m = 0; m < 4; ++m) { const int k = 64 * (m * 16 + fr) + k2;
+#pragma unroll
+            for (int bj = 0; bj < 2; ++bj) { const int ncol = u.pn * 256 + 128 * bj + 32 * wc + 8 * fq; const int b = ncol >> 9, ch = ncol & 511;
+                const f32x4 v0 = acc[0][bj][m][0] * sc, v1 = acc[0][bj][m][1] * sc;
+                u32x4 w; w.x = cvt_pk_bf16(v0[0], v0[1]); w.y = cvt_pk_bf16(v0[2], v0[3]); w.z = cvt_pk_bf16(v1[0], v1[1]); w.w = cvt_pk_bf16(v1[2], v1[3]);
+                *(u32x4*)(proj + (size_t)(b * 4096 + k) * INW + ch) = w; } }
+    }
+};
 struct EpiF2 {
-    static constexpr bool PERM = true;
+    static constexpr bool PERM = true, CHAIN = false;
     bf16_t* proj;
     __device__ __forceinline__ void operator()(AccRef acc, const Unit& u, int wr, int wc) const {
         const int ln_ = fresh_lane(), fr = ln_ & 15, fq = ln_ >> 4;
@@ -302,10 +383,11 @@
                     *(u32x4*)(rowp + bj * 128) = w; } }
     }
 };
+typedef f32x4 (&AccMut)[2][2][4][2];
 struct EpiBranch {
-    static constexpr bool PERM = false;
-    const bf16_t* proj; float* tmp; bf16_t* merged;
-    __device__ __forceinline__ void operator()(AccRef acc, const Unit& u, int wr, int wc) const {
+    static constexpr bool PERM = false, CHAIN = true;
+    const bf16_t* proj; bf16_t* merged;
+    __device__ __forceinline__ void operator()(AccMut acc, const Unit& u, int wr, int wc) const {
         const int ln_ = fresh_lane(), fr = ln_ & 15, fq = ln_ >> 4;
         const int br = u.aux; const int col0 = u.pn * 256 + wc * 32 + 4 * fq;
 #pragma unroll
@@ -316,16 +398,16 @@
                 for (int bj = 0; bj < 2; ++bj)
 #pragma unroll
                     for (int n = 0; n < 2; ++n) { const int col = col0 + bj * 128 + n * 16;
-                        const u32x2 gw = *(const u32x2*)(proj + row * INW + OFF_G + br * DM + col);
-                        f32x4 v = acc[ai][bj][m][n] * (f32x4){bflo(gw.x), bfhi(gw.x), bflo(gw.y), bfhi(gw.y)};
-                        float* tp = tmp + row * DM + col;
-                        if (br == 0) { *(f32x4*)tp = v; }
-                        else if (br == 1) { *(f32x4*)tp = *(const f32x4*)tp + v; }
-                        else { v = v + *(const f32x4*)tp; u32x2 w; w.x = cvt_pk_bf16(v[0], v[1]); w.y = cvt_pk_bf16(v[2], v[3]); *(u32x2*)(merged + row * DM + col) = w; } } }
+                        const bf16_t* gp = proj + row * INW + OFF_G + br * DM + col;
+                        const u32x2 gw = *(const u32x2*)gp; const f32x4 g = (f32x4){bflo(gw.x), bfhi(gw.x), bflo(gw.y), bfhi(gw.y)};
+                        if (br < 2) { const u32x2 hw = *(const u32x2*)(gp + DM);
+                            const f32x4 r = (f32x4){__builtin_amdgcn_rcpf(fmaxf(bflo(hw.x), 1e-30f)), __builtin_amdgcn_rcpf(fmaxf(bfhi(hw.x), 1e-30f)), __builtin_amdgcn_rcpf(fmaxf(bflo(hw.y), 1e-30f)), __builtin_amdgcn_rcpf(fmaxf(bfhi(hw.y), 1e-30f))};
+                            acc[ai][bj][m][n] = acc[ai][bj][m][n] * (g * r); }
+                        else { const f32x4 v = acc[ai][bj][m][n] * g; u32x2 w; w.x = cvt_pk_bf16(v[0], v[1]); w.y = cvt_pk_bf16(v[2], v[3]); *(u32x2*)(merged + row * DM + col) = w; } } }
     }
 };
 struct EpiResid {
-    static constexpr bool PERM = false;
+    static constexpr bool PERM = false, CHAIN = false;
     const float* src_lat; const float* src_ctx; float* dst_lat; float* dst_ctx; const float* gate;
     __device__ __forceinline__ void operator()(AccRef acc, const Unit& u, int wr, int wc) const {
         const int ln_ = fresh_lane(), fr = ln_ & 15, fq = ln_ >> 4;
@@ -345,7 +427,9 @@
                 for (int bj = 0; bj < 2; ++bj)
 #pragma unroll
                     for (int n = 0; n < 2; ++n) { const int col = col0 + bj * 128 + n * 16;
-                        *(f32x4*)(d0 + ro + col) = *(const f32x4*)(s0 + ro + col) + gv[bj][n] * acc[ai][bj][m][n]; } }
+                        if (u.aux) { const f32x4 v = gv[bj][n] * acc[ai][bj][m][n]; float* d = d0 + ro + col;
+                            unsafeAtomicAdd(d, v[0]); unsafeAtomicAdd(d + 1, v[1]); unsafeAtomicAdd(d + 2, v[2]); unsafeAtomicAdd(d + 3, v[3]); }
+                        else *(f32x4*)(d0 + ro + col) = *(const f32x4*)(s0 + ro + col) + gv[bj][n] * acc[ai][bj][m][n]; } }
     }
 };
 
@@ -363,7 +447,8 @@
         *(u32x4*)(WT + (size_t)(n0 + n) * ldk + koff + k0 + 8 * c) = o; }
     LDS_WAIT(); asm volatile("" ::: "memory");
 }
-__device__ __forceinline__ void convert_weights(const Args& a, int l, LAS float* scr, int gw, int NGW, int lane) {
+template <class AR>
+__device__ __forceinline__ void convert_weights(const AR& a, int l, LAS float* scr, int gw, int NGW, int lane) {
     unsigned char* ws = a.ws;
     const float* w_in = a.in[8] + (size_t)l * DM * INW; const float* w_f = a.in[13] + (size_t)l * 512 * DM; const float* w_na = a.in[14] + (size_t)l * 1024 * DM;
     const float* w_c = a.in[15] + (size_t)l * 512 * DM; const float* w_o = a.in[16] + (size_t)l * DM * DM; const float* w_up = a.in[17] + (size_t)l * DM * UPW; const float* w_dn = a.in[20] + (size_t)l * DFF * DM;
@@ -381,22 +466,27 @@
     }
 }
 __device__ __forceinline__ void dft_tables(unsigned char* ws, const LAS float* lut, int gw, int NGW, int lane) {
-    bf16_t* dft = (bf16_t*)(ws + WS_DFT); bf16_t* dftc = (bf16_t*)(ws + WS_DFTC);
-    for (int it = gw; it < 4096 + 256; it += NGW) {
-        if (it < 4096) { const int k = it;
-            for (int i = 0; i < 16; ++i) { const int n0 = (i * 64 + lane) * 8; const int nn = n0 & 4095, sh = n0 >= 4096 ? 1024 : 0; float v[8];
-#pragma unroll
-                for (int e = 0; e < 8; ++e) v[e] = lut[((k * (nn + e)) + sh) & 4095];
-                u32x4 w; w.x = cvt_pk_bf16(v[0], v[1]); w.y = cvt_pk_bf16(v[2], v[3]); w.z = cvt_pk_bf16(v[4], v[5]); w.w = cvt_pk_bf16(v[6], v[7]);
-                *(u32x4*)(dft + (size_t)k * 8192 + n0) = w; }
-        } else { const int k = it - 4096; const int n0 = lane * 8; const int nn = n0 & 255, sh = n0 >= 256 ? 1024 : 0; float v[8];
+    bf16_t* tt = (bf16_t*)(ws + WS_TT); bf16_t* ma = (bf16_t*)(ws + WS_MA); bf16_t* dftc = (bf16_t*)(ws + WS_DFTC);
+    const int half = lane >> 5, x0 = (lane & 31) * 2;
+    for (int it = gw; it < 16384 + 256 + 256; it += NGW) {
+        if (it < 16384) { const int k2 = it >> 8, k1 = it & 255; float v0 = 0.f, v1 = 0.f;
+            if (k1 < 64) { const int k = 64 * k1 + k2, sh = half ? 3072 : 0;
+                v0 = lut[(x0 * k + sh) & 4095]; v1 = lut[((x0 + 1) * k + sh) & 4095]; }
+            *(unsigned*)(tt + (size_t)it * 128 + half * 64 + x0) = cvt_pk_bf16(v0, v1);
+        } else if (it < 16384 + 256) { const int r = it - 16384; float v0 = 0.f, v1 = 0.f;
+            if ((r & 64) == 0) { const int k2 = r & 63, im = r >> 7;
+                const int sh = im ? (half ? 2048 : 1024) : (half ? 1024 : 0);
+                v0 = lut[(((x0 * k2) & 63) * 64 + sh) & 4095]; v1 = lut[((((x0 + 1) * k2) & 63) * 64 + sh) & 4095]; }
+            *(unsigned*)(ma + (size_t)r * 128 + half * 64 + x0) = cvt_pk_bf16(v0, v1);
+        } else { const int k = it - 16384 - 256; const int n0 = lane * 8; const int nn = n0 & 255, sh = n0 >= 256 ? 1024 : 0; float v[8];
 #pragma unroll
             for (int e = 0; e < 8; ++e) v[e] = lut[((((k * (nn + e)) & 255) * 16) + sh) & 4095];
             u32x4 w; w.x = cvt_pk_bf16(v[0], v[1]); w.y = cvt_pk_bf16(v[2], v[3]); w.z = cvt_pk_bf16(v[4], v[5]); w.w = cvt_pk_bf16(v[6], v[7]);
             *(u32x4*)(dftc + (size_t)k * 8192 + n0) = w; }
     }
 }
-__device__ __forceinline__ void mods_items(const Args& a, int gw, int NGW, int lane) {
+template <class AR>
+__device__ __forceinline__ void mods_items(const AR& a, int gw, int NGW, int lane) {
     float* mods = (float*)(a.ws + WS_MODS);
     for (int it = gw; it < 768; it += NGW) {
         const int l = it / 384, rem = it % 384, cch = rem >> 3, kp = rem & 7; const int col = cch * 256 + lane * 4, k0 = kp * 256;
@@ -420,7 +510,7 @@
 #pragma unroll
             for (int r = 0; r < 5; ++r) acc[r] += bv; }
 #pragma unroll
-        for (int r = 0; r < 5; ++r) { float* d = mods + ((size_t)l * 5 + r) * 12288 + col; atomicAdd(d, acc[r][0]); atomicAdd(d + 1, acc[r][1]); atomicAdd(d + 2, acc[r][2]); atomicAdd(d + 3, acc[r][3]); }
+        for (int r = 0; r < 5; ++r) { float* d = mods + ((size_t)l * 5 + r) * 12288 + col; unsafeAtomicAdd(d, acc[r][0]); unsafeAtomicAdd(d + 1, acc[r][1]); unsafeAtomicAdd(d + 2, acc[r][2]); unsafeAtomicAdd(d + 3, acc[r][3]); }
     }
 }
 __device__ __forceinline__ void norm_rows(const float* xlat, const float* xctx, const float* w, const float* mods_l, int shoff, int scoff, bf16_t* XN, int nrows, int gw, int NGW, int lane) {
@@ -655,46 +745,50 @@
     }
     __syncthreads();
 }
-constexpr int NPHASE = 22;
-__global__ void __launch_bounds__(512, 2) mega(Args a) {
+constexpr int NPHASE = 24;
+__global__ void __launch_bounds__(512, 2) mega(Args a_) {
     extern __shared__ __attribute__((aligned(16))) unsigned char lds_raw[];
     LAS unsigned char* lds = (LAS unsigned char*)lds_raw;
     cg::grid_group grid = cg::this_grid();
     const int G = gridDim.x, cu = blockIdx.x, NGW = G * 8, wave = __builtin_amdgcn_readfirstlane((int)threadIdx.x >> 6);
-    unsigned char* ws = a.ws;
-    unsigned* ctl = (unsigned*)(ws + WS_CTL);
-    bf16_t* PROJ = (bf16_t*)(ws + WS_BIG); bf16_t* XN = (bf16_t*)(ws + WS_XN); bf16_t* HMID = (bf16_t*)(ws + WS_HMID);
-    float* XC = (float*)(ws + WS_XC); float* mods = (float*)(ws + WS_MODS);
-    bf16_t* VT = (bf16_t*)(ws + WS_VT); bf16_t* VTC = (bf16_t*)(ws + WS_VTC);
 
     volatile LAS unsigned* xst = (volatile LAS unsigned*)(lds + 143360);
     if (threadIdx.x < 4) xst[threadIdx.x] = 0u;
     __syncthreads();
-    const XcdBarrier xbar = xcd_barrier_post((unsigned*)(ws + WS_BAR), xst);
-
-    for (int p = a.ph_lo; p < a.ph_hi; ++p) {
-        if (p > a.ph_lo) { if (p == 1) grid.sync(); else xcd_barrier(xbar); }
-        const int lane = fresh_lane();
-        const int tid = wave * 64 + lane, gw = cu * 8 + wave;
-        if (p == 0) {
+    const XcdBarrier xbar = xcd_barrier_post((unsigned*)(a_.ws + WS_BAR), xst);
+
+    const int ph_lo = a_.ph_lo, ph_hi = a_.ph_hi;
+    for (int p = ph_lo; p < ph_hi; ++p) {
+        if (p > ph_lo) { if (p == 1) grid.sync(); else xcd_barrier(xbar); }
+#define PH_IDS const int lane = fresh_lane(); const int tid = wave * 64 + lane, gw = cu * 8 + wave; (void)tid; (void)gw; (void)lane;
+        typedef const __attribute__((address_space(4))) Args KArgs;
+        KArgs* ap = (KArgs*)__builtin_amdgcn_kernarg_segment_ptr(); asm volatile("" : "+s"(ap));
+        KArgs& a = *ap;
+        unsigned char* ws = a.ws;
+        unsigned* ctl = (unsigned*)(ws + WS_CTL);
+        bf16_t* PROJ = (bf16_t*)(ws + WS_BIG); bf16_t* XN = (bf16_t*)(ws + WS_XN); bf16_t* HMID = (bf16_t*)(ws + WS_HMID);
+        float* XC = (float*)(ws + WS_XC); float* mods = (float*)(ws + WS_MODS);
+        bf16_t* VT = (bf16_t*)(ws + WS_VT); bf16_t* VTC = (bf16_t*)(ws + WS_VTC);
+        if (p == 0) { PH_IDS
             LAS float* lut = (LAS float*)(lds + 72 * 1024);
             for (int i = tid; i < 4096; i += 512) lut[i] = cospif((float)i * (1.0f / 2048.0f));
             __syncthreads();
             if (cu == 0) { bf16_t* dd = (bf16_t*)(ws + WS_DFTD);
                 for (int e = tid; e < 256 * 128; e += 512) { const int row = e >> 7, d = e & 127, j = row & 127; const float ang = (float)((j * d) & 127) * (1.0f / 64.0f);
                     const float v = row < 128 ? cospif(ang) : sinpif(ang); dd[e] = (bf16_t)(cvt_pk_bf16(v, 0.f) & 0xffffu); } }
+            for (int i = cu * 512 + tid; i < 1024 * DM / 4; i += G * 512) ((f32x4*)XC)[i] = ((const f32x4*)a.in[2])[i];
             mods_items(a, gw, NGW, lane);
             convert_weights(a, 0, (LAS float*)(lds + wave * 8704), gw, NGW, lane);
             dft_tables(ws, lut, gw, NGW, lane);
             continue;
         }
-        if (p == NPHASE - 1) { final_norm(a.out, a.in[21], gw, NGW, lane); continue; }
-        const int l = (p - 1) / 10, s = (p - 1) % 10;
+        if (p == NPHASE - 1) { PH_IDS final_norm(a.out, a.in[21], gw, NGW, lane); continue; }
+        const int l = (p - 1) / 11, s = (p - 1) % 11;
         const float* mods_l = mods + (size_t)l * 5 * 12288;
         const float* xlat = (l == 0) ? a.in[0] : a.out; const float* xctx = (l == 0) ? a.in[2] : XC;
         const int nMall = (l == 0) ? 68 : 64;
         switch (s) {
-        case 0: {
+        case 0: { PH_IDS
             if (l == 1) { LAS float* lut = (LAS float*)(lds + 72 * 1024);
                 for (int i = tid; i < 4096; i += 512) lut[i] = cospif((float)i * (1.0f / 2048.0f));
                 __syncthreads();
@@ -702,56 +796,67 @@
                 dft_tables(ws, lut, gw, NGW, lane); }
             norm_rows(xlat, xctx, a.in[6] + (size_t)l * DM, mods_l, 0, 2048, XN, MT, gw, NGW, lane);
         } break;
-        case 1: {
+        case 1: { PH_IDS
             SchedGrid S; S.so.init(nMall, 42, G, cu); S.A = (const char*)XN; S.B = (const char*)(ws + WS_WIN); S.tsA = (size_t)256 * DM * 2; S.tsB = (size_t)256 * DM * 2; S.nt = 32;
-            S.nextra = (l == 0) ? 0 : 32; S.ex_pm0 = 64; S.ex_pn0 = 6; S.ex_w = 8;
+            S.nextra = (l == 0) ? 0 : 32; S.ex_pm0 = 64; S.ex_pn0 = 6; S.ex_w = 8; S.ex_ks = 1;
             EpiInProj E{PROJ, VT, VTC};
             pg8::gemm_phase<EpiInProj, SchedGrid>(lds, tid, DM, DM, S, E);
         } break;
-        case 2: {
-            SchedF1 S{(const char*)(ws + WS_DFTD), (const char*)PROJ, G, cu, (l == 0) ? 16 : 0};
-            EpiF1 E{(bf16_t*)(ws + WS_PQT), (bf16_t*)(ws + WS_PQTC)};
-            pg8::gemm_phase<EpiF1, SchedF1>(lds, tid, 128, INW, S, E);
-            __syncthreads();
-            const int tid2 = wave * 64 + fresh_lane();
+        case 2: { PH_IDS
             const int nun = 512 + ((l == 0) ? 32 : 0);
             for (int u = cu; u < nun; u += G) { int row0, g;
                 if (u < 512) { const int b = u >> 7, ch = (u >> 2) & 31; g = u & 3; row0 = b * 4096 + ch * 128; }
                 else { const int e = u - 512; const int b = e >> 3, ch = (e >> 2) & 1; g = e & 3; row0 = MLAT + b * 256 + ch * 128; }
-                sgu_unit(PROJ, row0, g, a.in[10] + (size_t)l * 512, a.in[11] + ((size_t)l * 4 + g) * 128 * 128, a.in[12] + ((size_t)l * 4 + g) * 128, lds, tid2); }
-        } break;
-        case 3: {
-            SchedF2 S{(const char*)(ws + WS_DFT), (const char*)(ws + WS_PQT), (const char*)(ws + WS_DFTC), (const char*)(ws + WS_PQTC), G, cu, (l == 0) ? 8 : 0};
-            EpiF2 E{PROJ};
-            pg8::gemm_phase<EpiF2, SchedF2>(lds, tid, 8192, 8192, S, E);
+                sgu_unit(PROJ, row0, g, a.in[10] + (size_t)l * 512, a.in[11] + ((size_t)l * 4 + g) * 128 * 128, a.in[12] + ((size_t)l * 4 + g) * 128, lds, tid); }
+            __syncthreads();
+            { SchedF1L S{(const char*)(ws + WS_DFTD), (const char*)PROJ, G, cu}; EpiF1L E{(bf16_t*)(ws + WS_U)};
+              pg8::gemm_phase<EpiF1L, SchedF1L>(lds, wave * 64 + fresh_lane(), 128, INW, S, E); }
+            if (l == 0) { SchedF1 S{(const char*)(ws + WS_DFTD), (const char*)PROJ, G, (cu + 128) % G, 16}; EpiF1 E{nullptr, (bf16_t*)(ws + WS_PQTC)};
+              pg8::gemm_phase<EpiF1, SchedF1>(lds, wave * 64 + fresh_lane(), 128, INW, S, E); }
+        } break;
+        case 3: { PH_IDS
+            { SchedFA S{(const char*)(ws + WS_MA), (const char*)(ws + WS_U), G, cu}; EpiFA E{(bf16_t*)(ws + WS_ZBUF)};
+              pg8::gemm_phase<EpiFA, SchedFA>(lds, tid, 128, 128, S, E); }
+            if (l == 0) { SchedF2 S{(const char*)(ws + WS_DFTC), (const char*)(ws + WS_PQTC), G, (cu + 128) % G, 8}; EpiF2 E{PROJ};
+              pg8::gemm_phase<EpiF2, SchedF2>(lds, wave * 64 + fresh_lane(), 8192, 8192, S, E); }
             const int lane2 = fresh_lane();
-            const int ntask = 8192 + ((l == 0) ? 512 : 0); unsigned* cnt = ctl + 64 * l; const float* rpb = a.in[9] + (size_t)l * 8 * 15 * 31;
-            for (;;) { int t = 0; if (lane2 == 0) t = (int)atomicAdd(cnt, 1u); t = __builtin_amdgcn_readfirstlane(t); if (t >= ntask) break;
+            const int ntask = 8192 + ((l == 0) ? 512 : 0), lim = ntask / 2; unsigned* cnt = ctl + 64 * l; const float* rpb = a.in[9] + (size_t)l * 8 * 15 * 31;
+            for (;;) { int t = 0; if (lane2 == 0) t = (int)atomicAdd(cnt, 1u); t = __builtin_amdgcn_readfirstlane(t); if (t >= lim) break;
                 if (t < 8192) attn_task<true>(PROJ, VT, VTC, rpb, t, lane2); else attn_task<false>(PROJ, VT, VTC, rpb, t - 8192, lane2); }
         } break;
-        case 4: {
+        case 4: { PH_IDS
+            { SchedFB S{(const char*)(ws + WS_TT), (const char*)(ws + WS_ZBUF), G, cu}; EpiFB E{PROJ};
+              pg8::gemm_phase<EpiFB, SchedFB>(lds, tid, 128, 128, S, E); }
+            const int lane2 = fresh_lane();
+            const int ntask = 8192 + ((l == 0) ? 512 : 0), lim = ntask / 2; unsigned* cnt = ctl + 64 * l + 16; const float* rpb = a.in[9] + (size_t)l * 8 * 15 * 31;
+            for (;;) { int t = 0; if (lane2 == 0) t = (int)atomicAdd(cnt, 1u); t = __builtin_amdgcn_readfirstlane(t) + lim; if (t >= ntask) break;
+                if (t < 8192) attn_task<true>(PROJ, VT, VTC, rpb, t, lane2); else attn_task<false>(PROJ, VT, VTC, rpb, t - 8192, lane2); }
+        } break;
+        case 5: { PH_IDS
             SchedBranch S; S.so.init(nMall, 8, G, cu); S.proj = (const char*)PROJ; S.wbr = (const char*)(ws + WS_WBR);
-            EpiBranch E{PROJ, (float*)(ws + WS_TMP), XN};
+            EpiBranch E{PROJ, XN};
             pg8::gemm_phase<EpiBranch, SchedBranch>(lds, tid, INW, DM, S, E);
         } break;
-        case 5: {
-            SchedGrid S; S.so.init(nMall, 8, G, cu); S.A = (const char*)XN; S.B = (const char*)(ws + WS_WO); S.tsA = (size_t)256 * DM * 2; S.tsB = (size_t)256 * DM * 2; S.nt = 32; S.nextra = 0; S.ex_pm0 = 0; S.ex_pn0 = 0; S.ex_w = 1;
-            EpiResid E{xlat, xctx, a.out, XC, mods_l + 4096};
+        case 6: { PH_IDS
+            SchedGrid S; S.so.init(64, 8, G, cu); S.A = (const char*)XN; S.B = (const char*)(ws + WS_WO); S.tsA = (size_t)256 * DM * 2; S.tsB = (size_t)256 * DM * 2; S.nt = 32;
+            S.nextra = (l == 0) ? 32 * 8 : 0; S.ex_pm0 = 64; S.ex_pn0 = 0; S.ex_w = 8; S.ex_ks = 8;
+            EpiResid E{xlat, XC, a.out, XC, mods_l + 4096};
             pg8::gemm_phase<EpiResid, SchedGrid>(lds, tid, DM, DM, S, E);
         } break;
-        case 6: {
+        case 7: { PH_IDS
             norm_rows(a.out, XC, a.in[7] + (size_t)l * DM, mods_l, 6144, 8192, XN, nMall * 256, gw, NGW, lane);
         } break;
-        case 7: {
-            SchedGrid S; S.so.init(nMall, 44, G, cu); S.A = (const char*)XN; S.B = (const char*)(ws + WS_WUP); S.tsA = (size_t)256 * DM * 2; S.tsB = (size_t)256 * DM * 2; S.nt = 32; S.nextra = 0; S.ex_pm0 = 0; S.ex_pn0 = 0; S.ex_w = 1;
+        case 8: { PH_IDS
+            SchedGrid S; S.so.init(nMall, 44, G, cu); S.A = (const char*)XN; S.B = (const char*)(ws + WS_WUP); S.tsA = (size_t)256 * DM * 2; S.tsB = (size_t)256 * DM * 2; S.nt = 32; S.nextra = 0; S.ex_pm0 = 0; S.ex_pn0 = 0; S.ex_w = 1; S.ex_ks = 1;
             EpiPlain E{PROJ, UPW};
             pg8::gemm_phase<EpiPlain, SchedGrid>(lds, tid, DM, DM, S, E);
         } break;
-        case 8: {
+        case 9: { PH_IDS
             conv_items(PROJ, HMID, a.in[18] + (size_t)l * 3 * DFF, a.in[19] + (size_t)l * DFF, nMall * 256, cu * 512 + tid, G * 512);
         } break;
-        case 9: {
-            SchedGrid S; S.so.init(nMall, 8, G, cu); S.A = (const char*)HMID; S.B = (const char*)(ws + WS_WDN); S.tsA = (size_t)256 * DFF * 2; S.tsB = (size_t)256 * DFF * 2; S.nt = 88; S.nextra = 0; S.ex_pm0 = 0; S.ex_pn0 = 0; S.ex_w = 1;
+        case 10: { PH_IDS
+            SchedGrid S; S.so.init(64, 8, G, cu); S.A = (const char*)HMID; S.B = (const char*)(ws + WS_WDN); S.tsA = (size_t)256 * DFF * 2; S.tsB = (size_t)256 * DFF * 2; S.nt = 88;
+            S.nextra = (l == 0) ? 32 * 4 : 0; S.ex_pm0 = 64; S.ex_pn0 = 0; S.ex_w = 8; S.ex_ks = 4;
             EpiResid E{a.out, XC, a.out, XC, mods_l + 10240};
             pg8::gemm_phase<EpiResid, SchedGrid>(lds, tid, DFF, DFF, S, E);
         } break;
```

New measurement: 6.060 ms. About the same (-0.7%).
